# Kernel tuning notes

Hardware: AMD Instinct MI355X
Metric: run time of the kernel (lower is better)

## Reference

```python
"""One inference step of a hybrid flow-matching backbone (Hymba-style parallel head groups:
bidirectional RWKV-7 time mixing + chunked gMLP spatial gating, SwiGLU channel mixer, adaLN
modulation, context as an un-noised prefix sharing the trunk weights).

Inputs:
  x_prompt    (BATCH, SEQ, D_MODEL)          context tokens of new requests (group i)
  x_sample    (DEC_BATCH, DEC_SEQ, D_MODEL)  noisy latent tokens on a GRID_W-wide grid (group ii)
  state_rwkv  (DEC_BATCH, DEPTH, 2, N_HEADS_A, HEAD_A, HEAD_A) cached final context-scan states
              of group (ii) (axis 2: 0 = forward scan, 1 = backward scan; matrix S[v, k])
  c           (DEC_BATCH, D_MODEL)           conditioning vector of the latent requests
  c_ctx       (D_MODEL,)                     learned conditioning vector for context tokens
  + per-layer weights stacked on a leading DEPTH axis.
Outputs (tuple):
  y_prompt        (BATCH, SEQ, D_MODEL)          context stream after the last layer + final RMSNorm
  y_sample        (DEC_BATCH, DEC_SEQ, D_MODEL)  latent stream after the last layer + final RMSNorm
  new_state_rwkv  (BATCH, DEPTH, 2, N_HEADS_A, HEAD_A, HEAD_A) final context-scan states per layer
"""
import jax, jax.numpy as jnp
from jax import lax

D_MODEL = 2048
BATCH = 16
SEQ = 256
DEPTH = 4
DEC_BATCH = 4
DEC_SEQ = 4096

GRID_W = 64
D_MIX = D_MODEL
D_A = D_MIX // 2
HEAD_A = 64
N_HEADS_A = D_A // HEAD_A
D_B = D_MIX - D_A
N_GROUPS_B = 8
HEAD_B = D_B // N_GROUPS_B
CHUNK = 128
DECAY_LORA = 64
A_LORA = 64
GATE_LORA = 160
C_SHIFT = 3 * D_A + DECAY_LORA + A_LORA + GATE_LORA
P_IN = C_SHIFT + 2 * D_B
D_FF = -(-8 * D_MODEL // (3 * 256)) * 256
RMS_EPS = 1e-6
GN_EPS = HEAD_A * 1e-5
LN_EPS = 1e-5
F32 = jnp.float32


def _rmsnorm(x, g):
    xf = x.astype(F32)
    y = xf * lax.rsqrt(jnp.mean(xf * xf, axis=-1, keepdims=True) + RMS_EPS)
    return (y * g).astype(x.dtype)


def _shift_context(p, mu):
    prev = jnp.pad(p[:, :-1], ((0, 0), (1, 0), (0, 0)))
    nxt = jnp.pad(p[:, 1:], ((0, 0), (0, 1), (0, 0)))
    return p + mu[0] * (prev - p) + mu[1] * (nxt - p)


def _shift_grid(p, mu):
    B, T, C = p.shape
    rows = T // GRID_W
    g = p.reshape(B, rows, GRID_W, C)
    left = jnp.pad(g[:, :, :-1], ((0, 0), (0, 0), (1, 0), (0, 0)))
    right = jnp.pad(g[:, :, 1:], ((0, 0), (0, 0), (0, 1), (0, 0)))
    up = jnp.pad(g[:, :-1], ((0, 0), (1, 0), (0, 0), (0, 0)))
    down = jnp.pad(g[:, 1:], ((0, 0), (0, 1), (0, 0), (0, 0)))
    out = g + mu[0] * (left - g) + mu[1] * (right - g) + mu[2] * (up - g) + mu[3] * (down - g)
    return out.reshape(B, T, C)


def _delta_scan(r, w, k, v, aa, bb, s0, reverse):
    xs = tuple(jnp.moveaxis(t, 1, 0) for t in (r, w, k, v, aa, bb))

    def step(S, inp):
        r_t, w_t, k_t, v_t, a_t, b_t = inp
        sa = jnp.einsum('bhvk,bhk->bhv', S, a_t)
        S = S * w_t[:, :, None, :] + sa[..., None] * b_t[:, :, None, :] + v_t[..., None] * k_t[:, :, None, :]
        return S, jnp.einsum('bhvk,bhk->bhv', S, r_t)

    s_fin, ys = lax.scan(step, s0, xs, reverse=reverse)
    return jnp.moveaxis(ys, 0, 1), s_fin


def _group_norm(y, w, b):
    mean = jnp.mean(y, axis=-1, keepdims=True)
    yc = y - mean
    var = jnp.mean(yc * yc, axis=-1, keepdims=True)
    return yc * lax.rsqrt(var + GN_EPS) * w + b


def _rwkv7_bidir(p, s0, lp):
    dtype = p.dtype
    p = p.astype(F32)
    B, T, _ = p.shape
    r, k, v, wd, ad, gd = jnp.split(
        p, [D_A, 2 * D_A, 3 * D_A, 3 * D_A + DECAY_LORA, 3 * D_A + DECAY_LORA + A_LORA], axis=-1)
    heads = lambda t: t.reshape(B, T, N_HEADS_A, HEAD_A)
    kk = heads(k * lp['k_k'])
    kk = kk * lax.rsqrt(jnp.maximum(jnp.sum(kk * kk, axis=-1, keepdims=True), 1e-24))
    gate = jax.nn.sigmoid(gd) @ lp['g2']
    rh, vh = heads(r), heads(v)
    wt = jnp.tanh(wd)
    out = jnp.zeros((B, T, N_HEADS_A, HEAD_A), F32)
    finals = []
    for d in range(2):
        w_log = -jax.nn.softplus(-(lp['w0'][d] + wt @ lp['w2'][d])) - 0.5
        decay = heads(jnp.exp(-jnp.exp(w_log)))
        a = jax.nn.sigmoid(lp['a0'][d] + ad @ lp['a2'][d])
        kd = heads(k * (1.0 + (a - 1.0) * lp['k_a']))
        y, s_fin = _delta_scan(rh, decay, kd, vh, -kk, kk * heads(a),
                               s0[:, d].astype(F32), reverse=(d == 1))
        out = out + _group_norm(y, lp['gn_w'], lp['gn_b']) \
            + jnp.sum(rh * kd * lp['r_k'], axis=-1, keepdims=True) * vh
        finals.append(s_fin)
    o = (out.reshape(B, T, D_A) * gate).astype(dtype)
    return o, jnp.stack(finals, axis=1)


def _chunk_gmlp(p, lp):
    dtype = p.dtype
    B, T, _ = p.shape
    u, v = jnp.split(p, 2, axis=-1)
    v = v.astype(F32).reshape(B, T // CHUNK, CHUNK, N_GROUPS_B, HEAD_B)
    mean = jnp.mean(v, axis=-1, keepdims=True)
    vc = v - mean
    v = vc * lax.rsqrt(jnp.mean(vc * vc, axis=-1, keepdims=True) + LN_EPS) * lp['gmlp_ln_g'] + lp['gmlp_ln_b']
    s = jnp.einsum('gij,bnjgd->bnigd', lp['w_spatial'], v) + lp['b_spatial'].T[:, :, None]
    return (u * s.reshape(B, T, D_B)).astype(dtype)


def _layer(x, mod, s0, shift_fn, lp):
    sh1, sc1, g1, sh2, sc2, g2 = jnp.split(mod, 6, axis=-1)
    h = _rmsnorm(x, lp['norm1_g']) * (1.0 + sc1) + sh1
    p = h @ lp['w_in']
    o_a, s_fin = _rwkv7_bidir(shift_fn(p[..., :C_SHIFT], lp['mu_shift']), s0, lp)
    o_b = _chunk_gmlp(jax.nn.gelu(p[..., C_SHIFT:]), lp)
    x = x + g1 * (jnp.concatenate([o_a, o_b], axis=-1) @ lp['w_out'])
    h = _rmsnorm(x, lp['norm2_g']) * (1.0 + sc2) + sh2
    ff = (jax.nn.silu(h @ lp['w_ffn_gate']) * (h @ lp['w_ffn_up'])) @ lp['w_ffn_down']
    return x + g2 * ff, s_fin


def setup_inputs(seed: int = 0) -> dict:
    key = jax.random.key(seed)
    ks = jax.random.split(key, 32)
    nrm = lambda k, shape, s: jax.random.normal(k, shape, F32) * s
    L = DEPTH
    return {
        'x_prompt': nrm(ks[0], (BATCH, SEQ, D_MODEL), 1.0),
        'x_sample': nrm(ks[1], (DEC_BATCH, DEC_SEQ, D_MODEL), 1.0),
        'state_rwkv': nrm(ks[2], (DEC_BATCH, DEPTH, 2, N_HEADS_A, HEAD_A, HEAD_A), 1.0),
        'c': nrm(ks[3], (DEC_BATCH, D_MODEL), 1.0),
        'c_ctx': nrm(ks[4], (D_MODEL,), 1.0),
        'w_mod': nrm(ks[5], (L, D_MODEL, 6 * D_MODEL), 0.5 * D_MODEL ** -0.5),
        'b_mod': nrm(ks[6], (L, 6 * D_MODEL), 0.02),
        'norm1_g': 1.0 + nrm(ks[7], (L, D_MODEL), 0.05),
        'w_in': nrm(ks[8], (L, D_MODEL, P_IN), D_MODEL ** -0.5),
        'mu_shift': jax.random.uniform(ks[9], (L, 4, C_SHIFT), F32, 0.0, 0.5),
        'w0': jax.random.uniform(ks[10], (L, 2, D_A), F32, -4.0, 1.0),
        'w2': nrm(ks[11], (L, 2, DECAY_LORA, D_A), 0.5 * DECAY_LORA ** -0.5),
        'a0': nrm(ks[12], (L, 2, D_A), 0.5),
        'a2': nrm(ks[13], (L, 2, A_LORA, D_A), 0.5 * A_LORA ** -0.5),
        'g2': nrm(ks[14], (L, GATE_LORA, D_A), GATE_LORA ** -0.5),
        'k_k': 0.85 + nrm(ks[15], (L, D_A), 0.05),
        'k_a': 1.0 + nrm(ks[16], (L, D_A), 0.05),
        'r_k': nrm(ks[17], (L, N_HEADS_A, HEAD_A), 0.1),
        'gn_w': 1.0 + nrm(ks[18], (L, N_HEADS_A, HEAD_A), 0.05),
        'gn_b': nrm(ks[19], (L, N_HEADS_A, HEAD_A), 0.02),
        'gmlp_ln_g': 1.0 + nrm(ks[20], (L, N_GROUPS_B, HEAD_B), 0.05),
        'gmlp_ln_b': nrm(ks[21], (L, N_GROUPS_B, HEAD_B), 0.02),
        'w_spatial': nrm(ks[22], (L, N_GROUPS_B, CHUNK, CHUNK), CHUNK ** -0.5),
        'b_spatial': 1.0 + nrm(ks[23], (L, N_GROUPS_B, CHUNK), 0.05),
        'w_out': nrm(ks[24], (L, D_MIX, D_MODEL), D_MIX ** -0.5),
        'norm2_g': 1.0 + nrm(ks[25], (L, D_MODEL), 0.05),
        'w_ffn_gate': nrm(ks[26], (L, D_MODEL, D_FF), D_MODEL ** -0.5),
        'w_ffn_up': nrm(ks[27], (L, D_MODEL, D_FF), D_MODEL ** -0.5),
        'w_ffn_down': nrm(ks[28], (L, D_FF, D_MODEL), D_FF ** -0.5),
        'final_norm_g': 1.0 + nrm(ks[29], (D_MODEL,), 0.05),
    }


def reference(x_prompt, x_sample, state_rwkv, c, c_ctx, w_mod, b_mod, norm1_g, w_in, mu_shift,
              w0, w2, a0, a2, g2, k_k, k_a, r_k, gn_w, gn_b, gmlp_ln_g, gmlp_ln_b, w_spatial,
              b_spatial, w_out, norm2_g, w_ffn_gate, w_ffn_up, w_ffn_down, final_norm_g):
    x_ctx = x_prompt
    x_lat = x_sample
    s0_ctx = jnp.zeros((x_prompt.shape[0], 2, N_HEADS_A, HEAD_A, HEAD_A), F32)
    ctx_states = []
    for l in range(DEPTH):
        lp = {
            'norm1_g': norm1_g[l], 'w_in': w_in[l], 'mu_shift': mu_shift[l],
            'w0': w0[l], 'w2': w2[l], 'a0': a0[l], 'a2': a2[l], 'g2': g2[l],
            'k_k': k_k[l], 'k_a': k_a[l], 'r_k': r_k[l], 'gn_w': gn_w[l], 'gn_b': gn_b[l],
            'gmlp_ln_g': gmlp_ln_g[l], 'gmlp_ln_b': gmlp_ln_b[l],
            'w_spatial': w_spatial[l], 'b_spatial': b_spatial[l], 'w_out': w_out[l],
            'norm2_g': norm2_g[l], 'w_ffn_gate': w_ffn_gate[l], 'w_ffn_up': w_ffn_up[l],
            'w_ffn_down': w_ffn_down[l],
        }
        mod_ctx = (jax.nn.silu(c_ctx) @ w_mod[l] + b_mod[l])[None, None, :]
        mod_lat = (jax.nn.silu(c) @ w_mod[l] + b_mod[l])[:, None, :]
        x_ctx, s_ctx = _layer(x_ctx, mod_ctx, s0_ctx, _shift_context, lp)
        ctx_states.append(s_ctx)
        x_lat, _ = _layer(x_lat, mod_lat, state_rwkv[:, l], _shift_grid, lp)
    new_state_rwkv = jnp.stack(ctx_states, axis=1).astype(x_prompt.dtype)
    y_prompt = _rmsnorm(x_ctx, final_norm_g)
    y_sample = _rmsnorm(x_lat, final_norm_g)
    return (y_prompt, y_sample, new_state_rwkv)
```

## Files before the change

### kernel.hip

```cpp
#include <hip/hip_runtime.h>
#include <cstdio>
#include <cstdint>

#ifndef PROBE_DUP
#define PROBE_DUP -1
#endif
#ifndef PROBE_SUB
#define PROBE_SUB 0
#endif
#ifndef MK_N_LAUNCHES
#define MK_N_LAUNCHES 1
#endif

namespace pg8 {
#define PG8_LAS __attribute__((address_space(3)))
typedef unsigned short bf16_t;
typedef short bf16x8 __attribute__((ext_vector_type(8)));
typedef float f32x4 __attribute__((ext_vector_type(4)));
typedef unsigned u32x4 __attribute__((ext_vector_type(4)));
constexpr int BM = 256, BK = 64, HALF = 128, HTB = HALF * BK * 2  , STAGE_BYTES = 8 * HTB, NXCD = 8, WGM = 8;

__host__ __device__ __forceinline__ int lds_byte(int r, int c) { const int st = (r >> 4) * 2 + (c >> 5), rr = r & 15, cc = c & 31, ob = rr * 64 + cc * 2; return st * 1024 + (ob ^ (((ob >> 9) & 1) << 5)); }
__host__ __device__ __forceinline__ void stage_rc(int b, int& R, int& C) { const int st = b / 1024, sb = b % 1024, swz = sb ^ (((sb >> 9) & 1) << 5); R = (st >> 1) * 16 + swz / 64; C = (st & 1) * 32 + (swz % 64) / 2; }
__host__ __device__ __forceinline__ int perm32(int rho) { const int n = rho >> 4, i = rho & 15; return 8 * (i >> 2) + 4 * n + (i & 3); }

struct Unit { int pm, pn; };
struct Gemm { const bf16_t* A; const bf16_t* Bt; int M, N, K; };

struct StaticOrder {
    int nM, nN, nwg, G, c;
    __host__ __device__ void init(int M, int N, int G_, int c_) { nM = M / BM; nN = N / BM; nwg = nM * nN; G = G_; c = c_; }
    __host__ __device__ bool next(int i, Unit& u) const {
        const long L = (long)i * G + c; if (L >= nwg) return false;
        int wgid = (int)L; { const int q = nwg / NXCD, r = nwg % NXCD, xcd = wgid % NXCD, off = wgid / NXCD; wgid = (xcd < r ? xcd * (q + 1) : r * (q + 1) + (xcd - r) * q) + off; }
        const int nig = WGM * nN, gid = wgid / nig, fm = gid * WGM, gsz = (nM - fm) < WGM ? (nM - fm) : WGM;
        u.pm = fm + ((wgid % nig) % gsz); u.pn = (wgid % nig) / gsz; return true;
    }
    __device__ __forceinline__ void a_ready(const Unit&) const {}
    __device__ __forceinline__ void done(const Unit&) const {}
};

__device__ __forceinline__ unsigned cvt_pk_bf16(float lo, float hi) { unsigned r; asm volatile("v_cvt_pk_bf16_f32 %0, %1, %2" : "=v"(r) : "v"(lo), "v"(hi)); return r; }

template <class Epi, class Sched, bool ALIGN_EPI = false, bool SP2 = false>
__device__ __forceinline__ void gemm_phase(PG8_LAS unsigned char* lds, const Gemm g, const Sched& S, const Epi& E, int wid) {
    asm volatile("" : "+s"(wid)); int lane; asm volatile("v_mbcnt_lo_u32_b32 %0, -1, 0\n\tv_mbcnt_hi_u32_b32 %0, -1, %0" : "=v"(lane));
    const int tid = wid * 64 + lane, wr = wid >> 2, wc = wid & 3, fr = lane & 15, fq = lane >> 4;
    const int K = g.K, nt = K / BK;
    unsigned voffA[2], voffB[2];
#pragma unroll
    for (int i = 0; i < 2; ++i) { int R, C; stage_rc(tid * 16 + i * 8192, R, C); const int Rb = Epi::PERM ? ((R & ~31) + perm32(R & 31)) : R;
        voffA[i] = (unsigned)(R * K + C) * 2u; voffB[i] = (unsigned)(Rb * K + C) * 2u; }
    const size_t kstep = (size_t)(BK * 2);
    const size_t hstep = (size_t)HALF * K * 2;
    const size_t tstep = 2 * hstep;
    const unsigned ldsw = (unsigned)wid * 1024u;
    const int aoff = lds_byte(wr * 64 + fr, fq * 8), boff = lds_byte(wc * 32 + fr, fq * 8);
#define PG8_SA(b, h) (((b) * 2 + (h)) * HTB)
#define PG8_SB(b, h) ((4 + (b) * 2 + (h)) * HTB)
#define PG8_STAGE(bufoff, gbase, voff) do { _Pragma("unroll") for (int _i = 0; _i < 2; ++_i) \
        __builtin_amdgcn_global_load_lds((const unsigned*)((const char*)(gbase) + (voff)[_i]), (PG8_LAS unsigned*)(lds + (bufoff) + ldsw + _i * 8192), 16, 0, 0); } while (0)
#define PG8_LDA(dst, b, h) do { _Pragma("unroll") for (int m = 0; m < 4; ++m) _Pragma("unroll") for (int k = 0; k < 2; ++k) dst[m][k] = *(const PG8_LAS bf16x8*)(lds + PG8_SA(b, h) + aoff + m * 2048 + k * 1024); } while (0)
#define PG8_LDB(dst, b, h) do { _Pragma("unroll") for (int n = 0; n < 2; ++n) _Pragma("unroll") for (int k = 0; k < 2; ++k) dst[n][k] = *(const PG8_LAS bf16x8*)(lds + PG8_SB(b, h) + boff + n * 2048 + k * 1024); } while (0)
#define PG8_MMA(ai, bj, At, Bt) do { __builtin_amdgcn_s_setprio(1); _Pragma("unroll") for (int m = 0; m < 4; ++m) _Pragma("unroll") for (int n = 0; n < 2; ++n) _Pragma("unroll") for (int k = 0; k < 2; ++k) \
        acc[ai][bj][m][n] = __builtin_amdgcn_mfma_f32_16x16x32_bf16(Bt[n][k], At[m][k], acc[ai][bj][m][n], 0, 0, 0); __builtin_amdgcn_s_setprio(0); } while (0)
#define PG8_WAIT_V(n) asm volatile("s_waitcnt vmcnt(" #n ")" ::: "memory")
#define PG8_WAIT_L(n) asm volatile("s_waitcnt lgkmcnt(" #n ")" ::: "memory")
#define PG8_BAR __builtin_amdgcn_s_barrier()
#define PG8_SCHED __builtin_amdgcn_sched_barrier(0)
    Unit cur, nxt; int ui = 0;
    if (!S.next(0, cur)) return;
    f32x4 acc[2][2][4][2];
#pragma unroll
    for (int a = 0; a < 2; ++a)
#pragma unroll
        for (int b = 0; b < 2; ++b)
#pragma unroll
            for (int m = 0; m < 4; ++m)
#pragma unroll
                for (int n = 0; n < 2; ++n) acc[a][b][m][n] = (f32x4){0.f, 0.f, 0.f, 0.f};
    bf16x8 At[4][2], B0[2][2], B1[2][2];
    const char* cA = (const char*)g.A + (size_t)cur.pm * tstep; const char* cB = (const char*)g.Bt + (size_t)cur.pn * tstep;
    S.a_ready(cur);
    if constexpr (SP2) {
        PG8_STAGE(PG8_SB(0, 0), cB, voffB); PG8_STAGE(PG8_SB(0, 1), cB + hstep, voffB); PG8_STAGE(PG8_SA(0, 0), cA, voffA); PG8_STAGE(PG8_SA(0, 1), cA + hstep, voffA);
        if (wr == 1) PG8_BAR;
        PG8_WAIT_V(2); PG8_BAR;
        PG8_STAGE(PG8_SB(1, 0), cB + kstep, voffB); PG8_STAGE(PG8_SA(1, 0), cA + kstep, voffA); PG8_STAGE(PG8_SB(1, 1), cB + hstep + kstep, voffB);
        PG8_WAIT_V(6); PG8_BAR;
    } else {
        PG8_STAGE(PG8_SB(0, 0), cB, voffB); PG8_STAGE(PG8_SA(0, 0), cA, voffA); PG8_STAGE(PG8_SB(0, 1), cB + hstep, voffB); PG8_STAGE(PG8_SA(0, 1), cA + hstep, voffA);
        if (wr == 1) PG8_BAR;
        PG8_WAIT_V(4); PG8_BAR;
        PG8_STAGE(PG8_SB(1, 0), cB + kstep, voffB); PG8_STAGE(PG8_SA(1, 0), cA + kstep, voffA); PG8_STAGE(PG8_SB(1, 1), cB + hstep + kstep, voffB);
        PG8_WAIT_V(6); PG8_BAR;
    }
    for (;;) {
        const bool has_next = S.next(ui + 1, nxt);
        const char* nA = has_next ? (const char*)g.A + (size_t)nxt.pm * tstep : cA; const char* nB = has_next ? (const char*)g.Bt + (size_t)nxt.pn * tstep : cB;
        for (int t = 0; t < nt; t += 2) {
            const bool last = (t == nt - 2);
            const char* a1 = cA + (size_t)(t + 1) * kstep;
            const char* a2 = last ? nA : cA + (size_t)(t + 2) * kstep; const char* b2 = last ? nB : cB + (size_t)(t + 2) * kstep;
            const char* a3 = a2 + kstep; const char* b3 = b2 + kstep;
            if (last && has_next) S.a_ready(nxt);
            if constexpr (SP2) {
            PG8_LDB(B0, 0, 0); PG8_LDB(B1, 0, 1); PG8_SCHED; PG8_LDA(At, 0, 0); PG8_STAGE(PG8_SA(1, 1), a1 + hstep, voffA);
            PG8_WAIT_V(8); PG8_WAIT_L(0); PG8_BAR; PG8_MMA(0, 0, At, B0); PG8_MMA(0, 1, At, B1); PG8_BAR; PG8_SCHED;
            PG8_LDA(At, 0, 1); PG8_STAGE(PG8_SB(0, 0), b2, voffB); PG8_STAGE(PG8_SB(0, 1), b2 + hstep, voffB); PG8_STAGE(PG8_SA(0, 0), a2, voffA);
            PG8_WAIT_V(8); PG8_WAIT_L(0); PG8_BAR; PG8_MMA(1, 0, At, B0); PG8_MMA(1, 1, At, B1); PG8_BAR; PG8_SCHED;
            PG8_LDB(B0, 1, 0); PG8_LDB(B1, 1, 1); PG8_SCHED; PG8_LDA(At, 1, 0); PG8_STAGE(PG8_SA(0, 1), a2 + hstep, voffA);
            PG8_WAIT_V(8); PG8_WAIT_L(0); PG8_BAR; PG8_MMA(0, 0, At, B0); PG8_MMA(0, 1, At, B1); PG8_BAR; PG8_SCHED;
            PG8_LDA(At, 1, 1); PG8_STAGE(PG8_SB(1, 0), b3, voffB); PG8_STAGE(PG8_SB(1, 1), b3 + hstep, voffB); PG8_STAGE(PG8_SA(1, 0), a3, voffA);
            PG8_WAIT_V(8); PG8_WAIT_L(0); PG8_BAR; PG8_MMA(1, 0, At, B0); PG8_MMA(1, 1, At, B1); PG8_BAR; PG8_SCHED;
            } else {
            PG8_LDB(B0, 0, 0); PG8_SCHED; PG8_LDA(At, 0, 0); PG8_STAGE(PG8_SA(1, 1), a1 + hstep, voffA);
            PG8_WAIT_L(8); PG8_BAR; PG8_WAIT_L(0); PG8_MMA(0, 0, At, B0); PG8_BAR; PG8_SCHED;
            PG8_LDB(B1, 0, 1); PG8_STAGE(PG8_SB(0, 0), b2, voffB);
            PG8_BAR; PG8_WAIT_L(0); PG8_MMA(0, 1, At, B1); PG8_BAR;
            PG8_LDA(At, 0, 1); PG8_STAGE(PG8_SA(0, 0), a2, voffA);
            PG8_BAR; PG8_WAIT_L(0); PG8_MMA(1, 0, At, B0); PG8_BAR; PG8_SCHED;
            PG8_STAGE(PG8_SB(0, 1), b2 + hstep, voffB);
            PG8_WAIT_V(6); PG8_BAR; PG8_MMA(1, 1, At, B1); PG8_BAR;
            PG8_LDB(B0, 1, 0); PG8_SCHED; PG8_LDA(At, 1, 0); PG8_STAGE(PG8_SA(0, 1), a2 + hstep, voffA);
            PG8_WAIT_L(8); PG8_BAR; PG8_WAIT_L(0); PG8_MMA(0, 0, At, B0); PG8_BAR; PG8_SCHED;
            PG8_LDB(B1, 1, 1); PG8_STAGE(PG8_SB(1, 0), b3, voffB);
            PG8_BAR; PG8_WAIT_L(0); PG8_MMA(0, 1, At, B1); PG8_BAR;
            PG8_LDA(At, 1, 1); PG8_STAGE(PG8_SA(1, 0), a3, voffA);
            PG8_BAR; PG8_WAIT_L(0); PG8_MMA(1, 0, At, B0); PG8_BAR; PG8_SCHED;
            PG8_STAGE(PG8_SB(1, 1), b3 + hstep, voffB);
            PG8_WAIT_V(6); PG8_BAR; PG8_MMA(1, 1, At, B1); PG8_BAR;
            }
        }
        if constexpr (ALIGN_EPI) { if (wr == 0) PG8_BAR; }
        E(acc, cur, wr, wc, fr, fq); S.done(cur);
        if (!has_next) break;
#pragma unroll
        for (int a = 0; a < 2; ++a)
#pragma unroll
            for (int b = 0; b < 2; ++b)
#pragma unroll
                for (int m = 0; m < 4; ++m)
#pragma unroll
                    for (int n = 0; n < 2; ++n) acc[a][b][m][n] = (f32x4){0.f, 0.f, 0.f, 0.f};
        cur = nxt; cA = nA; cB = nB; ++ui;
        if constexpr (ALIGN_EPI) { if (wr == 1) PG8_BAR; }
    }
    PG8_WAIT_V(0);
    if constexpr (!ALIGN_EPI) { if (wr == 0) PG8_BAR; }
    PG8_BAR;
#undef PG8_SA
#undef PG8_SB
#undef PG8_STAGE
#undef PG8_LDA
#undef PG8_LDB
#undef PG8_MMA
#undef PG8_WAIT_V
#undef PG8_WAIT_L
#undef PG8_BAR
#undef PG8_SCHED
}
}

constexpr int NWAVES = 8;
constexpr int D = 2048, MCTX = 4096, MLAT = 16384, M = MCTX + MLAT, NL = 4;
constexpr int DA = 1024, NH = 16, DB = 1024, NG = 8, HB = 128;
constexpr int LW = 64, LAA = 64, LGT = 160;
constexpr int CSH = 3 * DA + LW + LAA + LGT;
constexpr int PIN = CSH + 2 * DB;
constexpr int PINP = 5632;
constexpr int DFF = 5632, NGU = 2 * DFF;
constexpr int MODW = 6 * D;
constexpr float RMS_EPS = 1e-6f, GN_EPS = 64.0f * 1e-5f, LN_EPS = 1e-5f;

constexpr size_t MiB = 1u << 20;
constexpr size_t WS_CTL = 0, CTL_ZERO_BYTES = 1 * MiB;
constexpr size_t WS_MOD = 1 * MiB;
constexpr size_t WS_W2T = 2 * MiB;
constexpr size_t WS_A2T = 3 * MiB;
constexpr size_t WS_G2T = 4 * MiB;
constexpr size_t WS_WSP = 6 * MiB;
constexpr size_t WS_BONUS = 7 * MiB;
constexpr size_t SZ_WIN = (size_t)PINP * D * 2, SZ_WOUT = (size_t)D * D * 2, SZ_WGU = (size_t)NGU * D * 2, SZ_WD = (size_t)D * DFF * 2;
constexpr size_t WS_WIN = 16 * MiB;
constexpr size_t WS_WOUT = WS_WIN + NL * SZ_WIN;
constexpr size_t WS_WGU = WS_WOUT + NL * SZ_WOUT;
constexpr size_t WS_WD = WS_WGU + NL * SZ_WGU;
constexpr size_t WS_H = WS_WD + NL * SZ_WD;
constexpr size_t WS_O = WS_H + (size_t)M * D * 2;
constexpr size_t WS_P = WS_O + (size_t)M * D * 2;
constexpr size_t WS_PS = WS_P + (size_t)M * PINP * 2;
constexpr size_t SZ_T16 = (size_t)M * DA * 2;
constexpr size_t WS_GATE = WS_PS + (size_t)M * CSH * 2;
constexpr size_t SZ_CH = (size_t)(M / 64) * NH * 2 * 8192;
constexpr size_t WS_PST = WS_GATE + SZ_T16;
constexpr size_t WS_NCT = WS_PST + SZ_CH;
constexpr size_t WS_PYT = WS_NCT + SZ_CH;
constexpr size_t WS_QYT = WS_PYT + SZ_CH;
constexpr size_t WS_VTG = WS_QYT + SZ_CH;
constexpr size_t WS_SC = WS_VTG + SZ_CH;
constexpr size_t WS_END1 = WS_SC + SZ_CH;
constexpr size_t WS_HID = WS_GATE;
constexpr size_t WS_END = WS_END1 > WS_HID + (size_t)M * DFF * 2 ? WS_END1 : WS_HID + (size_t)M * DFF * 2;
constexpr int CW_BAR = 4096;

constexpr int RING_BYTES = 131072;
constexpr int LDSCTL_OFF = 15 * 9216, MISC_OFF = LDSCTL_OFF + 320;
constexpr int LDS_BYTES = 147456;

#define GAS __attribute__((address_space(1)))
#define LAS __attribute__((address_space(3)))
typedef unsigned short bf16;
typedef float f32x4 __attribute__((ext_vector_type(4)));
typedef float f32x2 __attribute__((ext_vector_type(2)));
typedef short bf16x8 __attribute__((ext_vector_type(8)));
typedef unsigned u32x4 __attribute__((ext_vector_type(4)));
typedef unsigned u32x2 __attribute__((ext_vector_type(2)));
#define LDS_WAIT() asm volatile("s_waitcnt lgkmcnt(0)" ::: "memory")
#define VM_WAIT() asm volatile("s_waitcnt vmcnt(0)" ::: "memory")
__device__ __forceinline__ unsigned f2bf(float f) { unsigned u = __builtin_bit_cast(unsigned, f); return (u + 0x7fffu + ((u >> 16) & 1u)) >> 16; }
typedef __bf16 bf16x2_t __attribute__((ext_vector_type(2)));
__device__ __forceinline__ unsigned pk2(float lo, float hi) { return __builtin_bit_cast(unsigned, __builtin_convertvector((f32x2){lo, hi}, bf16x2_t)); }
__device__ __forceinline__ float bf2f(unsigned short b) { return __uint_as_float(((unsigned)b) << 16); }
__device__ __forceinline__ void unpack8(const u32x4 q, float (&f)[8]) {
    f[0] = __uint_as_float(q.x << 16); f[1] = __uint_as_float(q.x & 0xffff0000u); f[2] = __uint_as_float(q.y << 16); f[3] = __uint_as_float(q.y & 0xffff0000u);
    f[4] = __uint_as_float(q.z << 16); f[5] = __uint_as_float(q.z & 0xffff0000u); f[6] = __uint_as_float(q.w << 16); f[7] = __uint_as_float(q.w & 0xffff0000u); }
__device__ __forceinline__ u32x4 pack8(const float (&f)[8]) { u32x4 o; o.x = pk2(f[0], f[1]); o.y = pk2(f[2], f[3]); o.z = pk2(f[4], f[5]); o.w = pk2(f[6], f[7]); return o; }
__device__ __forceinline__ float fsigmoid(float x) { return __builtin_amdgcn_rcpf(1.0f + __expf(-x)); }
__device__ __forceinline__ float ftanh(float x) { return 1.0f - 2.0f * __builtin_amdgcn_rcpf(1.0f + __expf(2.0f * x)); }
__device__ __forceinline__ float gelu_tanh(float x) { const float u = 1.5957691216057308f * (x + 0.044715f * x * x * x); return x * __builtin_amdgcn_rcpf(1.0f + __expf(-u)); }
__device__ __forceinline__ int hw_lane() { int l; asm volatile("v_mbcnt_lo_u32_b32 %0, -1, 0\n\tv_mbcnt_hi_u32_b32 %0, -1, %0" : "=v"(l)); return l; }
#define SHX(v, X) __int_as_float(__builtin_amdgcn_ds_bpermute((lane ^ (X)) << 2, __float_as_int(v)))
#define WAVE_SUM(v) do { v += SHX(v, 1); v += SHX(v, 2); v += SHX(v, 4); v += SHX(v, 8); v += SHX(v, 16); v += SHX(v, 32); } while (0)

#define PH_LOCALS(F) int wave = (F).wave; asm volatile("" : "+s"(wave)); const int lane = hw_lane(); const int tid = wave * 64 + lane; \
    int bx = (F).bx, G = (F).G; asm volatile("" : "+s"(bx), "+s"(G)); (void)lane; (void)tid;
#define PH_LAYER(l) asm volatile("" : "+s"(l))

#define XB_TMO      128
#define XB_XCNT(j)  (256  + 64 * (j))
#define XB_XSUB(j)  (1280 + 64 * (j))
#define XB_XGEN(j)  (2304 + 64 * (j))
#define XB_TOP      3328
#define XB_TOPGEN   3392
#define XCD_BAR_WORDS 3456
#define XB_SPIN_CAP (1u << 18)

__device__ __forceinline__ unsigned xb_ld(unsigned* p)              { return __hip_atomic_load(p, __ATOMIC_RELAXED, __HIP_MEMORY_SCOPE_AGENT); }
__device__ __forceinline__ unsigned xb_add(unsigned* p, unsigned v) { return __hip_atomic_fetch_add(p, v, __ATOMIC_RELAXED, __HIP_MEMORY_SCOPE_AGENT); }
__device__ __forceinline__ unsigned xb_xcc_id() { return (unsigned)__builtin_amdgcn_s_getreg((3 << 11) | 20) & 0xFu; }
#define XB_SPIN(cond, bar) do { unsigned _sp = 0; while (cond) { __builtin_amdgcn_s_sleep(1); \
    if ((++_sp & 255u) == 0u) { if (xb_ld(&(bar)[XB_TMO])) break; if (_sp > XB_SPIN_CAP) { atomicAdd(&(bar)[XB_TMO], 1u); break; } } } } while (0)

struct XcdBarrier {
    unsigned* bar; unsigned x;
    volatile LAS unsigned* st;
};
__device__ __forceinline__ XcdBarrier xcd_barrier_post(unsigned* bar, volatile LAS unsigned* st) {
    XcdBarrier b; b.bar = bar; b.x = xb_xcc_id(); b.st = st;
    if (threadIdx.x == 0) (void)xb_add(&bar[XB_XCNT(b.x)], 1u);
    return b;
}
__device__ __forceinline__ void xcd_barrier_complete(unsigned* bar, unsigned x, unsigned& nloc, unsigned& nx) {
    const unsigned G = gridDim.x * gridDim.y * gridDim.z;
    unsigned sum, cnt, mine, sp = 0u;
    for (;;) {
        sum = 0u; cnt = 0u; mine = 0u;
#pragma unroll
        for (unsigned j = 0; j < 16; ++j) { const unsigned c = xb_ld(&bar[XB_XCNT(j)]); sum += c; cnt += (c > 0u) ? 1u : 0u; mine = (j == x) ? c : mine; }
        if (sum == G) break;
        __builtin_amdgcn_s_sleep(1);
        if ((++sp & 255u) == 0u) { if (xb_ld(&bar[XB_TMO])) break; if (sp > XB_SPIN_CAP) { atomicAdd(&bar[XB_TMO], 1u); break; } }
    }
    nloc = mine > 0u ? mine : 1u; nx = cnt > 0u ? cnt : 1u;
}
__device__ __forceinline__ void xcd_barrier(const XcdBarrier& b) {
    asm volatile("s_waitcnt vmcnt(0)" ::: "memory");
    __syncthreads();
    if (threadIdx.x == 0) {
        unsigned* bar = b.bar;
        __builtin_amdgcn_s_waitcnt(0);
        unsigned nloc = b.st[0], nx = b.st[1];
        if (nloc == 0u) { xcd_barrier_complete(bar, b.x, nloc, nx); b.st[0] = nloc; b.st[1] = nx; }
        const unsigned old = xb_add(&bar[XB_XSUB(b.x)], 1u);
        const unsigned gen = old / nloc;
        if (old + 1u == (gen + 1u) * nloc) {
            __builtin_amdgcn_fence(__ATOMIC_RELEASE, "agent");
            asm volatile("s_waitcnt vmcnt(0)" ::: "memory");
            const unsigned og = xb_add(&bar[XB_TOP], 1u);
            const unsigned tg = og / nx;
            if (og + 1u == (tg + 1u) * nx) xb_add(&bar[XB_TOPGEN], 1u);
            else XB_SPIN(xb_ld(&bar[XB_TOPGEN]) == tg, bar);
            __builtin_amdgcn_fence(__ATOMIC_ACQUIRE, "agent");
            xb_add(&bar[XB_XGEN(b.x)], 1u);
            asm volatile("s_waitcnt vmcnt(0)" ::: "memory");
        } else {
            XB_SPIN(xb_ld(&bar[XB_XGEN(b.x)]) == gen, bar);
            __builtin_amdgcn_fence(__ATOMIC_ACQUIRE, "agent");
            asm volatile("s_waitcnt vmcnt(0)" ::: "memory");
        }
    }
    __syncthreads();
}

struct Args {
    const float* in[30];
    float* out; unsigned char* ws;
    int ph_lo, ph_hi, li, pad;
};
enum { I_XP = 0, I_XS, I_STATE, I_C, I_CCTX, I_WMOD, I_BMOD, I_N1G, I_WIN, I_MU, I_W0, I_W2, I_A0, I_A2, I_G2, I_KK, I_KA, I_RK, I_GNW, I_GNB, I_LNG, I_LNB, I_WSP, I_BSP, I_WOUT, I_N2G, I_WG, I_WU, I_WD, I_FNG };

struct Frame {
    LAS unsigned char* lds;
    int tid, lane, wave, G, bx;
    const float* const* in;
    float* out; unsigned char* ws;
};

struct EpiP {
    static constexpr bool PERM = true, AFTER_DRAIN = false;
    bf16* O; int ldc; int gelu_from;
    __device__ __forceinline__ void operator()(const f32x4 (&acc)[2][2][4][2], const pg8::Unit& u, int wr, int wc, int fr, int fq) const {
        const int row0 = u.pm * 256 + wr * 64 + fr, col0 = u.pn * 256 + wc * 32 + 8 * fq;
#pragma unroll
        for (int ai = 0; ai < 2; ++ai)
#pragma unroll
            for (int m = 0; m < 4; ++m) { bf16* rowp = O + (size_t)(row0 + ai * 128 + m * 16) * ldc + col0;
#pragma unroll
                for (int bj = 0; bj < 2; ++bj) { f32x4 v0 = acc[ai][bj][m][0], v1 = acc[ai][bj][m][1];
                    if (col0 + bj * 128 >= gelu_from) {
#pragma unroll
                        for (int j = 0; j < 4; ++j) { v0[j] = gelu_tanh(v0[j]); v1[j] = gelu_tanh(v1[j]); } }
                    u32x4 w; w.x = pg8::cvt_pk_bf16(v0[0], v0[1]); w.y = pg8::cvt_pk_bf16(v0[2], v0[3]); w.z = pg8::cvt_pk_bf16(v1[0], v1[1]); w.w = pg8::cvt_pk_bf16(v1[2], v1[3]);
                    *(u32x4*)(rowp + bj * 128) = w; } }
    }
};
struct EpiRes {
    static constexpr bool PERM = false, AFTER_DRAIN = false;
    const float* xlo; const float* xhi; float* xout; const float* modl; int goff;
    __device__ __forceinline__ void operator()(const f32x4 (&acc)[2][2][4][2], const pg8::Unit& u, int wr, int wc, int fr, int fq) const {
        const int pm = u.pm; const int midx = pm < 16 ? 0 : 1 + ((pm - 16) >> 4);
        const float* gv = modl + (size_t)midx * MODW + goff;
        const float* base = pm < 16 ? xlo + (size_t)pm * 256 * D : xhi + (size_t)(pm - 16) * 256 * D;
        float* ob = xout + (size_t)pm * 256 * D;
        const int col0 = u.pn * 256 + wc * 32 + 4 * fq;
        f32x4 gvv[2][2];
#pragma unroll
        for (int bj = 0; bj < 2; ++bj)
#pragma unroll
            for (int n = 0; n < 2; ++n) gvv[bj][n] = *(const f32x4*)(gv + col0 + bj * 128 + n * 16);
#pragma unroll
        for (int ai = 0; ai < 2; ++ai)
#pragma unroll
            for (int m = 0; m < 4; ++m) { const size_t off = (size_t)(ai * 128 + wr * 64 + m * 16 + fr) * D + col0;
#pragma unroll
                for (int bj = 0; bj < 2; ++bj)
#pragma unroll
                    for (int n = 0; n < 2; ++n) { const f32x4 xo = *(const f32x4*)(base + off + bj * 128 + n * 16);
                        *(f32x4*)(ob + off + bj * 128 + n * 16) = xo + gvv[bj][n] * acc[ai][bj][m][n]; }
                if (m & 1) asm volatile("" ::: "memory"); }
    }
};
struct EpiSwi {
    static constexpr bool PERM = true, AFTER_DRAIN = false;
    bf16* O; int ldc;
    __device__ __forceinline__ void operator()(const f32x4 (&acc)[2][2][4][2], const pg8::Unit& u, int wr, int wc, int fr, int fq) const {
        const int row0 = u.pm * 256 + wr * 64 + fr, col0 = u.pn * 128 + wc * 32 + 8 * fq;
#pragma unroll
        for (int ai = 0; ai < 2; ++ai)
#pragma unroll
            for (int m = 0; m < 4; ++m) { bf16* rowp = O + (size_t)(row0 + ai * 128 + m * 16) * ldc + col0;
                float h[8];
#pragma unroll
                for (int n = 0; n < 2; ++n)
#pragma unroll
                    for (int j = 0; j < 4; ++j) { const float gt = acc[ai][0][m][n][j], up = acc[ai][1][m][n][j]; h[n * 4 + j] = gt * fsigmoid(gt) * up; }
                u32x4 w; w.x = pg8::cvt_pk_bf16(h[0], h[1]); w.y = pg8::cvt_pk_bf16(h[2], h[3]); w.z = pg8::cvt_pk_bf16(h[4], h[5]); w.w = pg8::cvt_pk_bf16(h[6], h[7]);
                *(u32x4*)rowp = w; }
    }
};

template <int MAP>
__device__ __forceinline__ void tr_item(const float* W, int K, int N, bf16* WT, LAS float* scr, int item, int lane) {
    const int nblk = N / 32, kb = item / nblk, nb = item % nblk, k0 = 64 * kb, n0 = 32 * nb;
#pragma unroll 8
    for (int i = 0; i < 32; ++i) { const int kk = 2 * i + (lane >> 5); scr[kk * 33 + (lane & 31)] = W[(size_t)(k0 + kk) * N + n0 + (lane & 31)]; }
    LDS_WAIT(); asm volatile("" ::: "memory");
    const int c = lane & 7;
#pragma unroll
    for (int j = 0; j < 4; ++j) { const int n = (lane >> 3) + 8 * j; const LAS float* s = scr + (8 * c) * 33 + n;
        u32x4 o; o.x = pk2(s[0 * 33], s[1 * 33]); o.y = pk2(s[2 * 33], s[3 * 33]); o.z = pk2(s[4 * 33], s[5 * 33]); o.w = pk2(s[6 * 33], s[7 * 33]);
        const int nn = n0 + n; const int orow = MAP == 0 ? nn : (256 * (nn >> 7) + (nn & 127) + (MAP == 2 ? 128 : 0));
        *(u32x4*)(WT + (size_t)orow * K + k0 + 8 * c) = o; }
    LDS_WAIT(); asm volatile("" ::: "memory");
}
__device__ __forceinline__ void p0_prologue(Frame& F) {
    PH_LOCALS(F);
    LAS float* scr = (LAS float*)(F.lds + wave * 16384);
    const int gw = bx * NWAVES + wave, NGW = G * NWAVES;
    constexpr int I_IN = (D / 64) * (PIN / 32), I_OUT = (D / 64) * (D / 32), I_GU = (D / 64) * (DFF / 32), I_DN = (DFF / 64) * (D / 32);
    constexpr int PL = I_IN + I_OUT + 2 * I_GU + I_DN;
    for (int it = gw; it < NL * PL; it += NGW) {
        const int l = it / PL; int r = it % PL;
        if (r < I_IN) { tr_item<0>(F.in[I_WIN] + (size_t)l * D * PIN, D, PIN, (bf16*)(F.ws + WS_WIN + l * SZ_WIN), scr, r, lane); continue; } r -= I_IN;
        if (r < I_OUT) { tr_item<0>(F.in[I_WOUT] + (size_t)l * D * D, D, D, (bf16*)(F.ws + WS_WOUT + l * SZ_WOUT), scr, r, lane); continue; } r -= I_OUT;
        if (r < I_GU) { tr_item<1>(F.in[I_WG] + (size_t)l * D * DFF, D, DFF, (bf16*)(F.ws + WS_WGU + l * SZ_WGU), scr, r, lane); continue; } r -= I_GU;
        if (r < I_GU) { tr_item<2>(F.in[I_WU] + (size_t)l * D * DFF, D, DFF, (bf16*)(F.ws + WS_WGU + l * SZ_WGU), scr, r, lane); continue; } r -= I_GU;
        tr_item<0>(F.in[I_WD] + (size_t)l * DFF * D, DFF, D, (bf16*)(F.ws + WS_WD + l * SZ_WD), scr, r, lane);
    }
    const int gt = bx * 512 + tid, NGT = G * 512;
    { constexpr int PADV = (PINP - PIN) * D * 2 / 16;
      for (int i = gt; i < NL * PADV; i += NGT) { const int l = i / PADV, r = i % PADV; ((u32x4*)(F.ws + WS_WIN + l * SZ_WIN + (size_t)PIN * D * 2))[r] = (u32x4){0u, 0u, 0u, 0u}; } }
    { bf16* w2t = (bf16*)(F.ws + WS_W2T); bf16* a2t = (bf16*)(F.ws + WS_A2T); bf16* g2t = (bf16*)(F.ws + WS_G2T); bf16* wsp = (bf16*)(F.ws + WS_WSP);
      for (int i = gt; i < NL * 2 * 1024 * 64; i += NGT) { const int k = i & 63, n = (i >> 6) & 1023, ld = i >> 16;
          w2t[i] = (bf16)f2bf(F.in[I_W2][((size_t)ld * 64 + k) * 1024 + n]); a2t[i] = (bf16)f2bf(F.in[I_A2][((size_t)ld * 64 + k) * 1024 + n]); }
      for (int i = gt; i < NL * 1024 * 160; i += NGT) { const int k = i % 160, n = (i / 160) & 1023, l = i / (160 * 1024);
          g2t[i] = (bf16)f2bf(F.in[I_G2][((size_t)l * 160 + k) * 1024 + n]); }
      for (int i = gt; i < NL * 8 * 128 * 128; i += NGT) wsp[i] = (bf16)f2bf(F.in[I_WSP][i]); }
    __syncthreads();
    { LAS float* sv = (LAS float*)F.lds;
      LAS float* red = (LAS float*)(F.lds + 40960);
      for (int i = tid; i < 5 * D; i += 512) { const int r = i / D, k = i % D; const float c = r == 0 ? F.in[I_CCTX][k] : F.in[I_C][(r - 1) * D + k]; sv[i] = c * fsigmoid(c); }
      __syncthreads();
      float* mod = (float*)(F.ws + WS_MOD);
      const int c4 = tid & 15, kg = tid >> 4;
      for (int item = bx; item < NL * (MODW / 64); item += G) {
          const int l = item / (MODW / 64), n0 = (item % (MODW / 64)) * 64;
          const float* W = F.in[I_WMOD] + (size_t)l * D * MODW + n0 + 4 * c4;
          f32x4 a[5];
#pragma unroll
          for (int r = 0; r < 5; ++r) a[r] = (f32x4){0.f, 0.f, 0.f, 0.f};
#pragma unroll 4
          for (int i = 0; i < 64; ++i) { const int k = i * 32 + kg; const f32x4 w = *(const f32x4*)(W + (size_t)k * MODW);
#pragma unroll
              for (int r = 0; r < 5; ++r) a[r] += w * sv[r * D + k]; }
#pragma unroll
          for (int r = 0; r < 5; ++r) *(LAS f32x4*)(red + (kg * 5 + r) * 64 + 4 * c4) = a[r];
          __syncthreads();
          if (tid < 320) { const int r = tid >> 6, n = tid & 63; float s = 0.f;
#pragma unroll 8
              for (int g = 0; g < 32; ++g) s += red[(g * 5 + r) * 64 + n];
              mod[((size_t)l * 5 + r) * MODW + n0 + n] = s + F.in[I_BMOD][(size_t)l * MODW + n0 + n]; }
          __syncthreads();
      } }
}

__device__ __forceinline__ void p_adaln(Frame& F, int l, int which, const float* xlo, const float* xhi) {
    PH_LOCALS(F); PH_LAYER(l);
    const int gw = bx * NWAVES + wave, NGW = G * NWAVES;
    const float* ng = (which == 0 ? F.in[I_N1G] : F.in[I_N2G]) + (size_t)l * D;
    const int shoff = which == 0 ? 0 : 3 * D, scoff = shoff + D;
    const float* mod = (const float*)(F.ws + WS_MOD);
    bf16* H = (bf16*)(F.ws + WS_H);
    for (int row = gw; row < M; row += NGW) {
        const float* xr = row < MCTX ? xlo + (size_t)row * D : xhi + (size_t)(row - MCTX) * D;
        const int midx = row < MCTX ? 0 : 1 + ((row - MCTX) >> 12);
        const float* md = mod + ((size_t)l * 5 + midx) * MODW;
        f32x4 v[8]; float ss = 0.f;
#pragma unroll
        for (int j = 0; j < 8; ++j) { v[j] = *(const f32x4*)(xr + 4 * lane + 256 * j); ss += (v[j].x * v[j].x + v[j].y * v[j].y) + (v[j].z * v[j].z + v[j].w * v[j].w); }
        WAVE_SUM(ss); const float rstd = 1.0f / sqrtf(ss * (1.0f / D) + RMS_EPS);
#pragma unroll
        for (int j = 0; j < 8; ++j) { const int c = 4 * lane + 256 * j;
            const f32x4 g4 = *(const f32x4*)(ng + c), sc = *(const f32x4*)(md + scoff + c), sh = *(const f32x4*)(md + shoff + c);
            const f32x4 o = v[j] * rstd * g4 * (sc + 1.0f) + sh;
            u32x2 w; w.x = pk2(o.x, o.y); w.y = pk2(o.z, o.w);
            *(u32x2*)(H + (size_t)row * D + c) = w; }
    }
}

__device__ __forceinline__ void load_shifted8(const bf16* P, const float* mu, int row, int col, float (&o)[8]) {
    float g[8]; unpack8(*(const u32x4*)(P + (size_t)row * PINP + col), g);
    float a[8];
#pragma unroll
    for (int j = 0; j < 8; ++j) a[j] = g[j];
    int nrow[4]; bool has[4]; int nn;
    if (row < MCTX) { const int t = row & 255; nn = 2; nrow[0] = row - 1; has[0] = t > 0; nrow[1] = row + 1; has[1] = t < 255; nrow[2] = row; has[2] = false; nrow[3] = row; has[3] = false; }
    else { const int t = (row - MCTX) & 4095, gc = t & 63, gr = t >> 6; nn = 4;
        nrow[0] = row - 1; has[0] = gc > 0; nrow[1] = row + 1; has[1] = gc < 63; nrow[2] = row - 64; has[2] = gr > 0; nrow[3] = row + 64; has[3] = gr < 63; }
#pragma unroll
    for (int q = 0; q < 4; ++q) {
        if (q < nn) {
            float nb[8];
            if (has[q]) unpack8(*(const u32x4*)(P + (size_t)nrow[q] * PINP + col), nb);
            else {
#pragma unroll
                for (int j = 0; j < 8; ++j) nb[j] = 0.f; }
            const f32x4 m0 = *(const f32x4*)(mu + q * CSH + col), m1 = *(const f32x4*)(mu + q * CSH + col + 4);
#pragma unroll
            for (int j = 0; j < 4; ++j) { a[j] += m0[j] * (nb[j] - g[j]); a[4 + j] += m1[j] * (nb[4 + j] - g[4 + j]); }
        }
    }
#pragma unroll
    for (int j = 0; j < 8; ++j) o[j] = a[j];
}
__device__ __forceinline__ void p_shift(Frame& F, int l) {
    PH_LOCALS(F); PH_LAYER(l);
    const bf16* P = (const bf16*)(F.ws + WS_P); bf16* PS = (bf16*)(F.ws + WS_PS);
    const float* mu = F.in[I_MU] + (size_t)l * 4 * CSH;
    constexpr int CG = CSH / 8;
    const int rpw = (M + G - 1) / G, rbeg = bx * rpw, rend = (rbeg + rpw < M) ? rbeg + rpw : M;
    if (tid < CG) {
        const int col = tid * 8; const int act = (col >= 3 * DA && col < 3 * DA + LW) ? 1 : (col >= 3 * DA + LW + LAA ? 2 : 0);
        f32x4 m[4][2];
#pragma unroll
        for (int q = 0; q < 4; ++q) { m[q][0] = *(const f32x4*)(mu + q * CSH + col); m[q][1] = *(const f32x4*)(mu + q * CSH + col + 4); }
        for (int r0 = rbeg; r0 < rend; r0 += 4) {
#pragma unroll
            for (int u = 0; u < 4; ++u) { const int row = r0 + u; if (row < rend) {
                const bf16* pc = P + (size_t)row * PINP + col;
                int nrow[4]; bool has[4]; int nn;
                if (row < MCTX) { const int t = row & 255; nn = 2; nrow[0] = -1; has[0] = t > 0; nrow[1] = 1; has[1] = t < 255; nrow[2] = 0; has[2] = false; nrow[3] = 0; has[3] = false; }
                else { const int t = (row - MCTX) & 4095, gc = t & 63, gr = t >> 6; nn = 4; nrow[0] = -1; has[0] = gc > 0; nrow[1] = 1; has[1] = gc < 63; nrow[2] = -64; has[2] = gr > 0; nrow[3] = 64; has[3] = gr < 63; }
                u32x4 raw[5]; raw[0] = *(const u32x4*)pc;
#pragma unroll
                for (int q = 0; q < 4; ++q) raw[1 + q] = (q < nn && has[q]) ? *(const u32x4*)(pc + (ptrdiff_t)nrow[q] * PINP) : (u32x4){0u, 0u, 0u, 0u};
                float g[8], a[8]; unpack8(raw[0], g);
#pragma unroll
                for (int jx = 0; jx < 8; ++jx) a[jx] = g[jx];
#pragma unroll
                for (int q = 0; q < 4; ++q) if (q < nn) { float nb[8]; unpack8(raw[1 + q], nb);
#pragma unroll
                    for (int jx = 0; jx < 4; ++jx) { a[jx] += m[q][0][jx] * (nb[jx] - g[jx]); a[4 + jx] += m[q][1][jx] * (nb[4 + jx] - g[4 + jx]); } }
                if (act == 1) {
#pragma unroll
                    for (int jx = 0; jx < 8; ++jx) a[jx] = ftanh(a[jx]); }
                else if (act == 2) {
#pragma unroll
                    for (int jx = 0; jx < 8; ++jx) a[jx] = fsigmoid(a[jx]); }
                *(u32x4*)(PS + (size_t)row * CSH + col) = pack8(a); } }
        }
    }
}

#define F4Z ((f32x4){0.f, 0.f, 0.f, 0.f})
__device__ __forceinline__ u32x2 pk4(const f32x4 a) { u32x2 w; w.x = pk2(a[0], a[1]); w.y = pk2(a[2], a[3]); return w; }
#define LBAR() do { asm volatile("s_waitcnt lgkmcnt(0)" ::: "memory"); __builtin_amdgcn_s_barrier(); asm volatile("" ::: "memory"); } while (0)
constexpr int VTS = 136;
typedef short s16x4g __attribute__((ext_vector_type(4)));
__device__ __forceinline__ bf16x8 frag_tr_ld(const LAS bf16* X, int ld, int kbase, int c0, int fr, int fq) {
    const LAS bf16* p = X + (kbase + 8 * fq + (fr >> 2)) * ld + c0 + 4 * (fr & 3);
    const s16x4g lo = __builtin_amdgcn_ds_read_tr16_b64_v4i16((LAS s16x4g*)p);
    const s16x4g hi = __builtin_amdgcn_ds_read_tr16_b64_v4i16((LAS s16x4g*)(p + 4 * ld));
    return (bf16x8){lo[0], lo[1], lo[2], lo[3], hi[0], hi[1], hi[2], hi[3]};
}
__device__ __forceinline__ void p_gmlp(Frame& F, int l) {
    PH_LOCALS(F); PH_LAYER(l);
    const bf16* P = (const bf16*)(F.ws + WS_P); bf16* O = (bf16*)(F.ws + WS_O);
    const bf16* wsp = (const bf16*)(F.ws + WS_WSP) + (size_t)l * 8 * 128 * 128;
    LAS bf16* VN = (LAS bf16*)F.lds;
    LAS bf16* ST = (LAS bf16*)(F.lds + 34816);
    const int fr = lane & 15, fq = lane >> 4;
    constexpr int NIT = (M / 128) * NG;
    const int jrow = tid >> 2, q4 = tid & 3;
    u32x4 pvv[4];
#define GM_ISSUE(item_) do { const bf16* src_ = P + (size_t)(((item_) >> 3) * 128 + jrow) * PINP + CSH + DB + 128 * ((item_) & 7) + 32 * q4; \
        _Pragma("unroll") for (int i_ = 0; i_ < 4; ++i_) pvv[i_] = *(const u32x4*)(src_ + 8 * i_); } while (0)
    if (bx < NIT) GM_ISSUE(bx);
    for (int item = bx; item < NIT; item += G) {
        const int cb = item >> 3, g = item & 7, R0 = cb * 128;
        u32x4 pu[4]; { const bf16* up = P + (size_t)(R0 + jrow) * PINP + CSH + 128 * g + 32 * q4;
#pragma unroll
            for (int i = 0; i < 4; ++i) pu[i] = *(const u32x4*)(up + 8 * i); }
        bf16x8 bw[4]; { const bf16* wa = wsp + ((size_t)g * 128 + 16 * wave + fr) * 128 + 8 * fq;
#pragma unroll
            for (int ks = 0; ks < 4; ++ks) bw[ks] = *(const bf16x8*)(wa + 32 * ks); }
        const float bsp = F.in[I_BSP][((size_t)l * 8 + g) * 128 + jrow];
        { float v[32];
#pragma unroll
          for (int i = 0; i < 4; ++i) { float f[8]; unpack8(pvv[i], f);
#pragma unroll
              for (int jj = 0; jj < 8; ++jj) v[8 * i + jj] = f[jj]; }
          float s = 0.f;
#pragma unroll
          for (int i = 0; i < 32; ++i) s += v[i];
          s += SHX(s, 1); s += SHX(s, 2);
          const float mean = s * (1.0f / 128.0f); float qq = 0.f;
#pragma unroll
          for (int i = 0; i < 32; ++i) { v[i] -= mean; qq += v[i] * v[i]; }
          qq += SHX(qq, 1); qq += SHX(qq, 2);
          const float rstd = 1.0f / sqrtf(qq * (1.0f / 128.0f) + LN_EPS);
          const float* lg = F.in[I_LNG] + ((size_t)l * 8 + g) * 128 + 32 * q4; const float* lb = F.in[I_LNB] + ((size_t)l * 8 + g) * 128 + 32 * q4;
#pragma unroll
          for (int i = 0; i < 4; ++i) { float o[8]; const f32x4 g0 = *(const f32x4*)(lg + 8 * i), g1 = *(const f32x4*)(lg + 8 * i + 4), b0 = *(const f32x4*)(lb + 8 * i), b1 = *(const f32x4*)(lb + 8 * i + 4);
#pragma unroll
              for (int jj = 0; jj < 4; ++jj) { o[jj] = v[8 * i + jj] * rstd * g0[jj] + b0[jj]; o[4 + jj] = v[8 * i + 4 + jj] * rstd * g1[jj] + b1[jj]; }
              *(LAS u32x4*)(VN + jrow * VTS + 32 * q4 + 8 * i) = pack8(o); } }
        if (item + G < NIT) GM_ISSUE(item + G);
        LBAR();
#pragma unroll
        for (int mt = 0; mt < 8; ++mt) { f32x4 acc = F4Z;
#pragma unroll
            for (int ks = 0; ks < 4; ++ks) acc = __builtin_amdgcn_mfma_f32_16x16x32_bf16(frag_tr_ld(VN, VTS, 32 * ks, 16 * mt, fr, fq), bw[ks], acc, 0, 0, 0);
            *(LAS u32x2*)(ST + (16 * wave + fr) * VTS + 16 * mt + 4 * fq) = pk4(acc); }
        LBAR();
        { bf16* op = O + (size_t)(R0 + jrow) * D + DA + 128 * g + 32 * q4;
#pragma unroll
          for (int i = 0; i < 4; ++i) { float sv[8], uv[8], o[8]; unpack8(*(const LAS u32x4*)(ST + jrow * VTS + 32 * q4 + 8 * i), sv); unpack8(pu[i], uv);
#pragma unroll
              for (int jj = 0; jj < 8; ++jj) o[jj] = uv[jj] * (sv[jj] + bsp);
              *(u32x4*)(op + 8 * i) = pack8(o); } }
    }
    LBAR();
#undef GM_ISSUE
}

constexpr int T16B = 9216, LD16 = 72, LD32 = 68;
#define SLOT(i) ((LAS bf16*)(lds + (i) * T16B))
#define SLOTF(i) ((LAS float*)(lds + (i) * T16B))
template <int NK>
__device__ __forceinline__ f32x4 tile_mm(const LAS bf16* A, int lda, const LAS bf16* B, int ldb, int fr, int fq, f32x4 acc) {
#pragma unroll
    for (int ks = 0; ks < NK; ++ks) { const bf16x8 a = *(const LAS bf16x8*)(A + fr * lda + 8 * fq + 32 * ks); const bf16x8 b = *(const LAS bf16x8*)(B + fr * ldb + 8 * fq + 32 * ks);
        acc = __builtin_amdgcn_mfma_f32_16x16x32_bf16(a, b, acc, 0, 0, 0); }
    return acc;
}
__device__ __forceinline__ void st_nat(LAS bf16* dst, int n0, int m0, int fr, int fq, const f32x4 a) { *(LAS u32x2*)(dst + (n0 + fr) * LD16 + m0 + 4 * fq) = pk4(a); }
__device__ __forceinline__ void st_rm(LAS bf16* dst, int n0, int m0, int fr, int fq, const f32x4 a) {
#pragma unroll
    for (int r = 0; r < 4; ++r) dst[(m0 + 4 * fq + r) * LD16 + n0 + fr] = (bf16)f2bf(a[r]); }
__device__ __forceinline__ f32x4 ld4bf(const LAS bf16* p) { const u32x2 w = *(const LAS u32x2*)p; return (f32x4){__uint_as_float(w.x << 16), __uint_as_float(w.x & 0xffff0000u), __uint_as_float(w.y << 16), __uint_as_float(w.y & 0xffff0000u)}; }

typedef short s16x4 __attribute__((ext_vector_type(4)));
__device__ __forceinline__ bf16x8 frag_tr(const LAS bf16* X, int kbase, int c0, int fr, int fq) {
    const LAS bf16* p = X + (kbase + 8 * fq + (fr >> 2)) * LD16 + c0 + 4 * (fr & 3);
    const s16x4 lo = __builtin_amdgcn_ds_read_tr16_b64_v4i16((LAS s16x4*)p);
    const s16x4 hi = __builtin_amdgcn_ds_read_tr16_b64_v4i16((LAS s16x4*)(p + 4 * LD16));
    return (bf16x8){lo[0], lo[1], lo[2], lo[3], hi[0], hi[1], hi[2], hi[3]};
}
__device__ __forceinline__ bf16x8 frag_rm(const LAS bf16* X, int r0, int ks, int fr, int fq) { return *(const LAS bf16x8*)(X + (r0 + fr) * LD16 + 8 * fq + 32 * ks); }
__device__ __forceinline__ f32x4 mm2(const bf16x8 (&a)[2], const bf16x8 (&b)[2], f32x4 acc) {
    acc = __builtin_amdgcn_mfma_f32_16x16x32_bf16(a[0], b[0], acc, 0, 0, 0); return __builtin_amdgcn_mfma_f32_16x16x32_bf16(a[1], b[1], acc, 0, 0, 0); }
__device__ __forceinline__ bf16x8 as_frag(const u32x4 q) { return __builtin_bit_cast(bf16x8, q); }

__device__ __forceinline__ void p_chunkA(Frame& F, int l) {
    PH_LOCALS(F); PH_LAYER(l);
    LAS unsigned char* lds = F.lds;
    const int lane0 = lane, lane00 = lane;
#define STG int lane_ = lane0; asm volatile("" : "+v"(lane_)); const int lane = lane_, fr = lane_ & 15, fq = lane_ >> 4, tid = wave * 64 + lane_, mt = wave >> 1, m0 = 16 * mt, np = (wave & 1) * 2; \
    (void)lane; (void)fr; (void)fq; (void)tid; (void)mt; (void)m0; (void)np;
    const bf16* PS = (const bf16*)(F.ws + WS_PS);
    const bf16* w2t = (const bf16*)(F.ws + WS_W2T) + (size_t)l * 2 * 1024 * 64;
    const bf16* a2t = (const bf16*)(F.ws + WS_A2T) + (size_t)l * 2 * 1024 * 64;
    const bf16* g2t = (const bf16*)(F.ws + WS_G2T) + (size_t)l * 1024 * 160;
    bf16* GATE = (bf16*)(F.ws + WS_GATE); float* BONUS = (float*)(F.ws + WS_BONUS);
    LAS float* gC = (LAS float*)(lds + 14 * T16B);
    LAS float* BT = (LAS float*)(lds + 14 * T16B + 256);
    u32x4 pf_w[2], pf_a[2], pf_g[5], pf_r, pf_k, pf_v; bf16x8 Bg[2][5], Bw[2][2], Ba[2][2]; float biw[2], bia[2];
#define CA_ISSUE(item_, d_) do { const int ci_ = (item_) >> 4, h_ = (item_) & 15, R0_ = ci_ * 64; int lane0 = lane00; asm volatile("" : "+v"(lane0)); \
        const bf16* arow_ = PS + (size_t)(R0_ + 16 * (wave >> 1) + (lane0 & 15)) * CSH + 3 * DA + 8 * (lane0 >> 4); \
        pf_w[0] = *(const u32x4*)arow_; pf_w[1] = *(const u32x4*)(arow_ + 32); pf_a[0] = *(const u32x4*)(arow_ + 64); pf_a[1] = *(const u32x4*)(arow_ + 96); \
        if ((d_) == 0) { _Pragma("unroll") for (int ks_ = 0; ks_ < 5; ++ks_) { pf_g[ks_] = *(const u32x4*)(arow_ + 128 + 32 * ks_); \
            _Pragma("unroll") for (int nn_ = 0; nn_ < 2; ++nn_) Bg[nn_][ks_] = *(const bf16x8*)(g2t + (size_t)(64 * h_ + 16 * ((wave & 1) * 2 + nn_) + (lane0 & 15)) * 160 + 8 * (lane0 >> 4) + 32 * ks_); } } \
        _Pragma("unroll") for (int nn_ = 0; nn_ < 2; ++nn_) { const int n_ = 64 * h_ + 16 * ((wave & 1) * 2 + nn_) + (lane0 & 15); \
            biw[nn_] = F.in[I_W0][((size_t)l * 2 + (d_)) * DA + n_]; bia[nn_] = F.in[I_A0][((size_t)l * 2 + (d_)) * DA + n_]; \
            _Pragma("unroll") for (int ks_ = 0; ks_ < 2; ++ks_) { Bw[nn_][ks_] = *(const bf16x8*)(w2t + ((size_t)(d_) * 1024 + n_) * 64 + 8 * (lane0 >> 4) + 32 * ks_); Ba[nn_][ks_] = *(const bf16x8*)(a2t + ((size_t)(d_) * 1024 + n_) * 64 + 8 * (lane0 >> 4) + 32 * ks_); } } \
        const int tid_ = wave * 64 + lane0, tau_ = tid_ >> 3, pos_ = (d_) ? 63 - tau_ : tau_; const bf16* rrow_ = PS + (size_t)(R0_ + pos_) * CSH + 64 * h_ + (tid_ & 7) * 8; \
        pf_r = *(const u32x4*)rrow_; pf_k = *(const u32x4*)(rrow_ + DA); pf_v = *(const u32x4*)(rrow_ + 2 * DA); } while (0)
    if (bx < (M / 64) * NH) CA_ISSUE(bx, 0);
    int hcur = -1;
    LAS float* HC = (LAS float*)(lds + 14 * T16B + 1280);
    for (int item = bx; item < (M / 64) * NH; item += G) {
        const int ci = item >> 4, h = item & 15, R0 = ci * 64;
        if (h != hcur) { hcur = h;
            LBAR();
            { const int t_ = wave * 64 + lane0; if (t_ < 192) { const int w_ = t_ >> 6, c_ = t_ & 63; HC[t_] = (w_ == 0 ? F.in[I_KK] : (w_ == 1 ? F.in[I_KA] : F.in[I_RK]))[(size_t)l * DA + 64 * h + c_]; } } }
        for (int d = 0; d < 2; ++d) {
            const size_t qi = ((size_t)ci * 16 + h) * 2 + d;
            const bf16x8 cBw[2][2] = {{Bw[0][0], Bw[0][1]}, {Bw[1][0], Bw[1][1]}}, cBa[2][2] = {{Ba[0][0], Ba[0][1]}, {Ba[1][0], Ba[1][1]}}; const float cbw[2] = {biw[0], biw[1]}, cba[2] = {bia[0], bia[1]};
            u32x4 cw[2] = {pf_w[0], pf_w[1]}, ca[2] = {pf_a[0], pf_a[1]}, cg[5] = {pf_g[0], pf_g[1], pf_g[2], pf_g[3], pf_g[4]}; const u32x4 cr = pf_r, ck = pf_k, cv = pf_v;
            for (int repA = 0; repA < (PROBE_SUB == 1 ? 2 : 1); ++repA) {
            { STG; LAS float* AL = SLOTF(5); LAS float* LW = SLOTF(7);
              bf16x8 aw[2], aa[2];
#pragma unroll
              for (int ks = 0; ks < 2; ++ks) { aw[ks] = as_frag(cw[ks]); aa[ks] = as_frag(ca[ks]); }
#pragma unroll
              for (int nn = 0; nn < 2; ++nn) { const int nl = 16 * (np + nn) + fr, n = 64 * h + nl;
                  const f32x4 accw = mm2(aw, cBw[nn], F4Z), acca = mm2(aa, cBa[nn], F4Z);
                  const float biasw = cbw[nn], biasa = cba[nn]; (void)n;
                  float lw[4], c[4];
#pragma unroll
                  for (int r = 0; r < 4; ++r) lw[r] = -0.6065306597126334f * fsigmoid(biasw + accw[r]);
                  if (d == 0) { c[0] = lw[0]; c[1] = c[0] + lw[1]; c[2] = c[1] + lw[2]; c[3] = c[2] + lw[3]; }
                  else { c[3] = lw[3]; c[2] = c[3] + lw[2]; c[1] = c[2] + lw[1]; c[0] = c[1] + lw[0]; }
                  const float tot = d == 0 ? c[3] : c[0];
                  const float t1 = SHX(tot, 16), t2 = SHX(tot, 32), t3 = SHX(tot, 48);
                  float off = 0.f;
                  { const int q1 = fq ^ 1, q2 = fq ^ 2, q3 = fq ^ 3;
                    off += (d ? q1 > fq : q1 < fq) ? t1 : 0.f; off += (d ? q2 > fq : q2 < fq) ? t2 : 0.f; off += (d ? q3 > fq : q3 < fq) ? t3 : 0.f; }
#pragma unroll
                  for (int r = 0; r < 4; ++r) { const int pos = m0 + 4 * fq + r, tau = d ? 63 - pos : pos;
                      LW[tau * LD32 + nl] = c[r] + off; AL[tau * LD32 + nl] = fsigmoid(biasa + acca[r]); }
                  if (fq == 0) BT[(d ? 3 - mt : mt) * 64 + nl] = (tot + t1) + (t2 + t3); }
              if (d == 0) {
                  bf16x8 ag[5];
#pragma unroll
                  for (int ks = 0; ks < 5; ++ks) ag[ks] = as_frag(cg[ks]);
#pragma unroll
                  for (int nn = 0; nn < 2; ++nn) { const int n = 64 * h + 16 * (np + nn) + fr; f32x4 acc = F4Z;
#pragma unroll
                      for (int ks = 0; ks < 5; ++ks) acc = __builtin_amdgcn_mfma_f32_16x16x32_bf16(ag[ks], Bg[nn][ks], acc, 0, 0, 0);
#pragma unroll
                      for (int r = 0; r < 4; ++r) GATE[(size_t)(R0 + m0 + 4 * fq + r) * DA + n] = (bf16)f2bf(acc[r]); } } }
            LBAR();
            { STG; const LAS float* AL = SLOTF(5); const LAS float* LW = SLOTF(7);
              const int tau = tid >> 3, c8 = (tid & 7) * 8, pos = d ? 63 - tau : tau, row = R0 + pos, chn = 64 * h + c8, blk = tau >> 4;
              float r[8], k[8], v[8];
              unpack8(cr, r); unpack8(ck, k); const u32x4 vraw = cv; unpack8(vraw, v);
              float offb[8], totC[8];
#pragma unroll
              for (int j = 0; j < 8; ++j) { offb[j] = 0.f; totC[j] = 0.f; }
#pragma unroll
              for (int b = 0; b < 4; ++b) { const f32x4 x0 = *(const LAS f32x4*)(BT + b * 64 + c8), x1 = *(const LAS f32x4*)(BT + b * 64 + c8 + 4);
#pragma unroll
                  for (int j = 0; j < 4; ++j) { totC[j] += x0[j]; totC[4 + j] += x1[j]; if (b < blk) { offb[j] += x0[j]; offb[4 + j] += x1[j]; } } }
              float kk[8], ss = 0.f, ckk[8], cka[8], crk[8];
#pragma unroll
              for (int j = 0; j < 8; ++j) { ckk[j] = HC[c8 + j]; cka[j] = HC[64 + c8 + j]; crk[j] = HC[128 + c8 + j]; }
#pragma unroll
              for (int j = 0; j < 8; ++j) { kk[j] = k[j] * ckk[j]; ss += kk[j] * kk[j]; }
              ss += SHX(ss, 1); ss += SHX(ss, 2); ss += SHX(ss, 4);
              const float rn = 1.0f / sqrtf(fmaxf(ss, 1e-24f));
              float alv[8], csv[8], csm[8];
              { const f32x4 a0 = *(const LAS f32x4*)(AL + tau * LD32 + c8), a1 = *(const LAS f32x4*)(AL + tau * LD32 + c8 + 4), c0 = *(const LAS f32x4*)(LW + tau * LD32 + c8), c1 = *(const LAS f32x4*)(LW + tau * LD32 + c8 + 4);
                const int tm = (tau & 15) ? tau - 1 : tau; const f32x4 e0 = *(const LAS f32x4*)(LW + tm * LD32 + c8), e1 = *(const LAS f32x4*)(LW + tm * LD32 + c8 + 4);
#pragma unroll
                for (int j = 0; j < 4; ++j) { alv[j] = a0[j]; alv[4 + j] = a1[j]; csv[j] = c0[j] + offb[j]; csv[4 + j] = c1[j] + offb[4 + j];
                    csm[j] = (tau & 15) ? e0[j] + offb[j] : offb[j]; csm[4 + j] = (tau & 15) ? e1[j] + offb[4 + j] : offb[4 + j]; } }
              float at[8], rt[8], bt[8], kt[8], bh[8], kh[8], bon = 0.f;
#pragma unroll
              for (int j = 0; j < 8; ++j) { const float al = alv[j], cs = csv[j], csC = totC[j];
                  const float kkn = kk[j] * rn, kd = k[j] * (1.0f + (al - 1.0f) * cka[j]), bb = kkn * al;
                  bon += r[j] * kd * crk[j];
                  const float encs = __expf(-cs), eh = __expf(csC - cs);
                  at[j] = -__expf(csm[j]) * kkn; rt[j] = __expf(cs) * r[j]; bt[j] = encs * bb; kt[j] = encs * kd; bh[j] = eh * bb; kh[j] = eh * kd;
                  if (tau == 63) gC[c8 + j] = __expf(csC); }
              *(LAS u32x4*)(SLOT(0) + tau * LD16 + c8) = pack8(at); *(LAS u32x4*)(SLOT(1) + tau * LD16 + c8) = pack8(rt);
              *(LAS u32x4*)(SLOT(2) + tau * LD16 + c8) = pack8(bt); *(LAS u32x4*)(SLOT(3) + tau * LD16 + c8) = pack8(kt);
              *(LAS u32x4*)(SLOT(4) + tau * LD16 + c8) = pack8(bh); *(LAS u32x4*)(SLOT(9) + tau * LD16 + c8) = pack8(kh);
              *(LAS u32x4*)(SLOT(10) + tau * LD16 + c8) = vraw;
              bon += SHX(bon, 1); bon += SHX(bon, 2); bon += SHX(bon, 4);
              if ((tid & 7) == 0) BONUS[((size_t)d * M + row) * NH + h] = bon; }
            LBAR();
            }
            { const int nitem = d == 0 ? item : item + G, nd = d ^ 1; if (nitem < (M / 64) * NH) CA_ISSUE(nitem, nd); }
            for (int repB = 0; repB < (PROBE_SUB == 2 ? 2 : 1); ++repB) {
            { STG; bf16x8 aB[2], aA[2], aK[2];
#pragma unroll
              for (int ks = 0; ks < 2; ++ks) { aB[ks] = frag_rm(SLOT(2), m0, ks, fr, fq); aA[ks] = frag_rm(SLOT(0), m0, ks, fr, fq); aK[ks] = frag_rm(SLOT(3), m0, ks, fr, fq); }
#pragma unroll
              for (int nn = 0; nn < 2; ++nn) { const int n0 = 16 * (np + nn), n = n0 + fr; bf16x8 bA[2], bB[2], bK[2], bR[2];
#pragma unroll
                  for (int ks = 0; ks < 2; ++ks) { bA[ks] = frag_rm(SLOT(0), n0, ks, fr, fq); bB[ks] = frag_rm(SLOT(2), n0, ks, fr, fq); bK[ks] = frag_rm(SLOT(3), n0, ks, fr, fq); bR[ks] = frag_rm(SLOT(1), n0, ks, fr, fq); }
                  f32x4 p0 = mm2(aB, bA, F4Z), p1 = mm2(aA, bB, F4Z), p2 = mm2(aA, bK, F4Z), p3 = mm2(aB, bR, F4Z), p4 = mm2(aK, bR, F4Z), t0;
#pragma unroll
                  for (int r = 0; r < 4; ++r) { const int m = m0 + 4 * fq + r;
                      p0[r] = m < n ? p0[r] : 0.f; p1[r] = n < m ? p1[r] : 0.f; p2[r] = n < m ? p2[r] : 0.f; p3[r] = m <= n ? p3[r] : 0.f; p4[r] = m <= n ? p4[r] : 0.f;
                      t0[r] = p1[r] + (m == n ? 1.0f : 0.f); }
                  st_nat(SLOT(5), n0, m0, fr, fq, p0); st_nat(SLOT(6), n0, m0, fr, fq, p1); st_nat(SLOT(7), n0, m0, fr, fq, t0);
                  st_nat(SLOT(8), n0, m0, fr, fq, p2); st_nat(SLOT(11), n0, m0, fr, fq, p3); st_nat(SLOT(12), n0, m0, fr, fq, p4); } }
            LBAR();
            { STG; bf16x8 aR[2], aT[2];
#pragma unroll
              for (int ks = 0; ks < 2; ++ks) { aR[ks] = frag_rm(SLOT(6), m0, ks, fr, fq); aT[ks] = frag_rm(SLOT(5), m0, ks, fr, fq); }
#pragma unroll
              for (int nn = 0; nn < 2; ++nn) { const int n0 = 16 * (np + nn); bf16x8 bT[2], bR[2];
#pragma unroll
                  for (int ks = 0; ks < 2; ++ks) { bT[ks] = frag_rm(SLOT(5), n0, ks, fr, fq); bR[ks] = frag_rm(SLOT(6), n0, ks, fr, fq); }
                  st_nat(SLOT(3), n0, m0, fr, fq, mm2(aR, bT, F4Z)); st_nat(SLOT(2), n0, m0, fr, fq, mm2(aT, bR, F4Z)); } }
            LBAR();
#pragma unroll
            for (int kq = 1; kq <= 5; ++kq) {
                STG; const int pin_rm = (kq & 1) ? 2 : 6, pin_t = (kq & 1) ? 3 : 5, pout_rm = (kq & 1) ? 6 : 2, pout_t = (kq & 1) ? 5 : 3, tin = (kq & 1) ? 7 : 13, tout = (kq & 1) ? 13 : 7;
                bf16x8 aPT[2], aPR[2];
#pragma unroll
                for (int ks = 0; ks < 2; ++ks) { aPT[ks] = frag_rm(SLOT(pin_t), m0, ks, fr, fq); aPR[ks] = frag_rm(SLOT(pin_rm), m0, ks, fr, fq); }
#pragma unroll
                for (int nn = 0; nn < 2; ++nn) { const int n0 = 16 * (np + nn); bf16x8 bT[2], bPT[2], bPR[2];
#pragma unroll
                    for (int ks = 0; ks < 2; ++ks) { bT[ks] = frag_rm(SLOT(tin), n0, ks, fr, fq); bPT[ks] = frag_rm(SLOT(pin_t), n0, ks, fr, fq); bPR[ks] = frag_rm(SLOT(pin_rm), n0, ks, fr, fq); }
                    st_nat(SLOT(tout), n0, m0, fr, fq, mm2(aPT, bT, ld4bf(SLOT(tin) + (n0 + fr) * LD16 + m0 + 4 * fq)));
                    if (kq < 5) { st_nat(SLOT(pout_t), n0, m0, fr, fq, mm2(aPR, bPT, F4Z)); st_nat(SLOT(pout_rm), n0, m0, fr, fq, mm2(aPT, bPR, F4Z)); } }
                LBAR();
            }
            { STG; const int xt = wave, n0 = 16 * (xt & 3); bf16x8 b[2];
              if (xt < 4) { b[0] = frag_rm(SLOT(11), n0, 0, fr, fq); b[1] = frag_rm(SLOT(11), n0, 1, fr, fq); }
              else { b[0] = frag_tr(SLOT(4), 0, n0, fr, fq); b[1] = frag_tr(SLOT(4), 32, n0, fr, fq); }
#pragma unroll
              for (int mm = 0; mm < 4; ++mm) { bf16x8 a[2] = {frag_rm(SLOT(13), 16 * mm, 0, fr, fq), frag_rm(SLOT(13), 16 * mm, 1, fr, fq)};
                  st_nat(xt < 4 ? SLOT(5) : SLOT(6), n0, 16 * mm, fr, fq, mm2(a, b, F4Z)); } }
            LBAR();
            }
            for (int repC = 0; repC < (PROBE_SUB == 3 ? 2 : 1); ++repC) {
            { STG; bf16x8 aAt[2] = {frag_tr(SLOT(0), 0, m0, fr, fq), frag_tr(SLOT(0), 32, m0, fr, fq)}, aAk[2] = {frag_rm(SLOT(8), m0, 0, fr, fq), frag_rm(SLOT(8), m0, 1, fr, fq)};
              bf16* pyt = (bf16*)(F.ws + WS_PYT) + qi * 4096; bf16* qyt = (bf16*)(F.ws + WS_QYT) + qi * 4096; bf16* pst = (bf16*)(F.ws + WS_PST) + qi * 4096;
#pragma unroll
              for (int nn = 0; nn < 2; ++nn) { const int n0 = 16 * (np + nn), n = n0 + fr, mb = m0 + 4 * fq;
                  bf16x8 bRb[2] = {frag_rm(SLOT(5), n0, 0, fr, fq), frag_rm(SLOT(5), n0, 1, fr, fq)}, bBh[2] = {frag_rm(SLOT(6), n0, 0, fr, fq), frag_rm(SLOT(6), n0, 1, fr, fq)};
                  const f32x4 py = mm2(aAt, bRb, ld4bf(SLOT(1) + n * LD16 + mb)), qy = mm2(aAk, bRb, ld4bf(SLOT(12) + n * LD16 + mb));
                  f32x4 psi, qsi;
#pragma unroll
                  for (int r = 0; r < 4; ++r) { psi[r] = (mb + r == n) ? gC[n] : 0.f; qsi[r] = bf2f(SLOT(9)[(mb + r) * LD16 + n]); }
                  const f32x4 ps = mm2(aAt, bBh, psi), qs = mm2(aAk, bBh, qsi);
                  *(u32x2*)(pyt + n * 64 + mb) = pk4(py); *(u32x2*)(qyt + n * 64 + mb) = pk4(qy); *(u32x2*)(pst + n * 64 + mb) = pk4(ps);
                  st_nat(SLOT(2), n0, m0, fr, fq, qs); } }
            LBAR();
            { STG; bf16* nct = (bf16*)(F.ws + WS_NCT) + qi * 4096; bf16* vtg = (bf16*)(F.ws + WS_VTG) + qi * 4096;
              bf16x8 a[2] = {frag_rm(SLOT(2), m0, 0, fr, fq), frag_rm(SLOT(2), m0, 1, fr, fq)};
#pragma unroll
              for (int nn = 0; nn < 2; ++nn) { const int n0 = 16 * (np + nn); bf16x8 b[2] = {frag_tr(SLOT(10), 0, n0, fr, fq), frag_tr(SLOT(10), 32, n0, fr, fq)};
                  *(u32x2*)(nct + (n0 + fr) * 64 + m0 + 4 * fq) = pk4(mm2(a, b, F4Z));
                  if (mt == 0) { *(bf16x8*)(vtg + (n0 + fr) * 64 + 8 * fq) = b[0]; *(bf16x8*)(vtg + (n0 + fr) * 64 + 32 + 8 * fq) = b[1]; } } }
            LBAR();
            }
        }
    }
#undef STG
#undef CA_ISSUE
}

__device__ __forceinline__ void p_chunkB(Frame& F, int l) {
    PH_LOCALS(F); PH_LAYER(l);
    const int fr = lane & 15, fq = lane >> 4;
    LAS bf16* Sl = (LAS bf16*)(F.lds + wave * 2304);
    const bf16* PST = (const bf16*)(F.ws + WS_PST); const bf16* NCT = (const bf16*)(F.ws + WS_NCT); bf16* SC = (bf16*)(F.ws + WS_SC);
    for (int t = bx + G * wave; t < 2560; t += G * NWAVES) {
        const bool lat = t < 512; const int tt = lat ? t : t - 512; const int chain = tt >> 2, vb = tt & 3;
        const int b = chain >> 5, h = (chain >> 1) & 15, d = chain & 1;
        const int cb = lat ? 64 + b * 64 : b * 4, NC = lat ? 64 : 4;
        f32x4 S[4];
        if (lat) { const float* src = F.in[I_STATE] + ((((size_t)b * NL + l) * 2 + d) * NH + h) * 4096 + (size_t)(16 * vb + fr) * 64 + 4 * fq;
#pragma unroll
            for (int T = 0; T < 4; ++T) S[T] = *(const f32x4*)(src + 16 * T); }
        else {
#pragma unroll
            for (int T = 0; T < 4; ++T) S[T] = (f32x4){0.f, 0.f, 0.f, 0.f}; }
        bf16x8 Apf[4][8]; u32x2 Npf[4][4];
#define CB_QI(step) ((((size_t)(cb + (d ? NC - 1 - (step) : (step)))) * 16 + h) * 2 + d)
#define CB_LOAD(u, step) do { const size_t q_ = CB_QI(step); const bf16* ps_ = PST + q_ * 4096 + fr * 64 + 8 * fq; const bf16* nc_ = NCT + q_ * 4096 + (16 * vb + fr) * 64 + 4 * fq; \
        _Pragma("unroll") for (int mt_ = 0; mt_ < 4; ++mt_) { Apf[u][2 * mt_] = *(const bf16x8*)(ps_ + mt_ * 1024); Apf[u][2 * mt_ + 1] = *(const bf16x8*)(ps_ + mt_ * 1024 + 32); Npf[u][mt_] = *(const u32x2*)(nc_ + 16 * mt_); } } while (0)
        CB_LOAD(0, 0); CB_LOAD(1, 1); CB_LOAD(2, 2); CB_LOAD(3, 3);
        for (int g = 0; g < NC; g += 4) {
#pragma unroll
            for (int u = 0; u < 4; ++u) {
                const int step = g + u; const size_t q = CB_QI(step);
                bf16* scg = SC + q * 4096 + (16 * vb + fr) * 64 + 4 * fq;
                asm volatile("" ::: "memory");
#pragma unroll
                for (int T = 0; T < 4; ++T) { const u32x2 w = pk4(S[T]); *(LAS u32x2*)(Sl + fr * LD16 + 16 * T + 4 * fq) = w; *(u32x2*)(scg + 16 * T) = w; }
                asm volatile("s_waitcnt lgkmcnt(0)" ::: "memory");
                const bf16x8 b0 = *(const LAS bf16x8*)(Sl + fr * LD16 + 8 * fq), b1 = *(const LAS bf16x8*)(Sl + fr * LD16 + 8 * fq + 32);
#pragma unroll
                for (int mt = 0; mt < 4; ++mt) { const u32x2 nw = Npf[u][mt];
                    f32x4 acc = (f32x4){__uint_as_float(nw.x << 16), __uint_as_float(nw.x & 0xffff0000u), __uint_as_float(nw.y << 16), __uint_as_float(nw.y & 0xffff0000u)};
                    acc = __builtin_amdgcn_mfma_f32_16x16x32_bf16(Apf[u][2 * mt], b0, acc, 0, 0, 0);
                    acc = __builtin_amdgcn_mfma_f32_16x16x32_bf16(Apf[u][2 * mt + 1], b1, acc, 0, 0, 0);
                    S[mt] = acc; }
                asm volatile("s_waitcnt lgkmcnt(0)" ::: "memory");
                if (step + 4 < NC) CB_LOAD(u, step + 4);
            }
        }
#undef CB_LOAD
#undef CB_QI
        if (!lat) { float* dst = F.out + (size_t)M * D + ((((size_t)b * NL + l) * 2 + d) * NH + h) * 4096 + (size_t)(16 * vb + fr) * 64 + 4 * fq;
#pragma unroll
            for (int T = 0; T < 4; ++T) *(f32x4*)(dst + 16 * T) = S[T]; }
    }
}

__device__ __forceinline__ void p_chunkC(Frame& F, int l) {
    PH_LOCALS(F); PH_LAYER(l);
    LAS unsigned char* lds = F.lds;
    const int fr = lane & 15, fq = lane >> 4, d = wave >> 2, nb = wave & 3;
    const bf16* PS = (const bf16*)(F.ws + WS_PS); const bf16* GATE = (const bf16*)(F.ws + WS_GATE); const float* BONUS = (const float*)(F.ws + WS_BONUS);
    bf16* O = (bf16*)(F.ws + WS_O);
    constexpr int NIT = (M / 64) * NH;
    bf16x8 fa[4][4], fb[4]; u32x4 pv, pg; float pb0, pb1;
#define CC_ISSUE(item_) do { const int ci_ = (item_) >> 4, h_ = (item_) & 15; const size_t qi_ = ((size_t)ci_ * 16 + h_) * 2 + d; \
        const bf16* sc_ = (const bf16*)(F.ws + WS_SC) + qi_ * 4096 + fr * 64 + 8 * fq; const bf16* vt_ = (const bf16*)(F.ws + WS_VTG) + qi_ * 4096 + fr * 64 + 8 * fq; \
        const bf16* py_ = (const bf16*)(F.ws + WS_PYT) + qi_ * 4096 + (16 * nb + fr) * 64 + 8 * fq; const bf16* qy_ = (const bf16*)(F.ws + WS_QYT) + qi_ * 4096 + (16 * nb + fr) * 64 + 8 * fq; \
        fb[0] = *(const bf16x8*)py_; fb[1] = *(const bf16x8*)(py_ + 32); fb[2] = *(const bf16x8*)qy_; fb[3] = *(const bf16x8*)(qy_ + 32); \
        _Pragma("unroll") for (int vt4_ = 0; vt4_ < 4; ++vt4_) { fa[vt4_][0] = *(const bf16x8*)(sc_ + vt4_ * 1024); fa[vt4_][1] = *(const bf16x8*)(sc_ + vt4_ * 1024 + 32); fa[vt4_][2] = *(const bf16x8*)(vt_ + vt4_ * 1024); fa[vt4_][3] = *(const bf16x8*)(vt_ + vt4_ * 1024 + 32); } \
        const int row_ = ci_ * 64 + (tid >> 3), chn_ = 64 * h_ + (tid & 7) * 8; \
        pv = *(const u32x4*)(PS + (size_t)row_ * CSH + 2 * DA + chn_); pg = *(const u32x4*)(GATE + (size_t)row_ * DA + chn_); pb0 = BONUS[(size_t)row_ * NH + h_]; pb1 = BONUS[((size_t)M + row_) * NH + h_]; } while (0)
    if (bx < NIT) CC_ISSUE(bx);
    for (int item = bx; item < NIT; item += G) {
        const int ci = item >> 4, h = item & 15, R0 = ci * 64;
        f32x4 acc[4]; float s = 0.f;
#pragma unroll
        for (int vtile = 0; vtile < 4; ++vtile) { f32x4 a = F4Z;
#pragma unroll
            for (int ks = 0; ks < 4; ++ks) a = __builtin_amdgcn_mfma_f32_16x16x32_bf16(fa[vtile][ks], fb[ks], a, 0, 0, 0);
            acc[vtile] = a; s += (a[0] + a[1]) + (a[2] + a[3]); }
        const u32x4 cv = pv, cgt = pg; const float bon = pb0 + pb1;
        if (item + G < NIT) CC_ISSUE(item + G);
        s += SHX(s, 16); s += SHX(s, 32);
        const float mean = s * (1.0f / 64.0f); float qv = 0.f;
#pragma unroll
        for (int vtile = 0; vtile < 4; ++vtile) { acc[vtile] = acc[vtile] - mean; const f32x4 a = acc[vtile]; qv += (a[0] * a[0] + a[1] * a[1]) + (a[2] * a[2] + a[3] * a[3]); }
        qv += SHX(qv, 16); qv += SHX(qv, 32);
        const float rstd = 1.0f / sqrtf(qv * (1.0f / 64.0f) + GN_EPS);
        const int tau = 16 * nb + fr, pos = d ? 63 - tau : tau;
        LAS float* Yd = (LAS float*)(lds + d * 17408);
#pragma unroll
        for (int vtile = 0; vtile < 4; ++vtile) { const int v0 = 16 * vtile + 4 * fq;
            const f32x4 gw = *(const f32x4*)(F.in[I_GNW] + (size_t)l * DA + 64 * h + v0), gb = *(const f32x4*)(F.in[I_GNB] + (size_t)l * DA + 64 * h + v0);
            *(LAS f32x4*)(Yd + pos * LD32 + v0) = acc[vtile] * rstd * gw + gb; }
        LBAR();
        { const int pos2 = tid >> 3, c8 = (tid & 7) * 8, row = R0 + pos2, chn = 64 * h + c8;
          const LAS float* Y0 = (const LAS float*)lds; const LAS float* Y1 = (const LAS float*)(lds + 17408);
          float v[8], gt[8], o[8]; unpack8(cv, v); unpack8(cgt, gt);
          const f32x4 y00 = *(const LAS f32x4*)(Y0 + pos2 * LD32 + c8), y01 = *(const LAS f32x4*)(Y0 + pos2 * LD32 + c8 + 4), y10 = *(const LAS f32x4*)(Y1 + pos2 * LD32 + c8), y11 = *(const LAS f32x4*)(Y1 + pos2 * LD32 + c8 + 4);
#pragma unroll
          for (int j = 0; j < 4; ++j) { o[j] = (y00[j] + y10[j] + bon * v[j]) * gt[j]; o[4 + j] = (y01[j] + y11[j] + bon * v[4 + j]) * gt[4 + j]; }
          *(u32x4*)(O + (size_t)row * D + chn) = pack8(o); }
        LBAR();
    }
#undef CC_ISSUE
}

__device__ __forceinline__ void p_final(Frame& F) {
    PH_LOCALS(F);
    const int gw = bx * NWAVES + wave, NGW = G * NWAVES;
    const float* fg = F.in[I_FNG];
    for (int row = gw; row < M; row += NGW) {
        float* xr = F.out + (size_t)row * D;
        f32x4 v[8]; float ss = 0.f;
#pragma unroll
        for (int j = 0; j < 8; ++j) { v[j] = *(const f32x4*)(xr + 4 * lane + 256 * j); ss += (v[j].x * v[j].x + v[j].y * v[j].y) + (v[j].z * v[j].z + v[j].w * v[j].w); }
        WAVE_SUM(ss); const float rstd = 1.0f / sqrtf(ss * (1.0f / D) + RMS_EPS);
#pragma unroll
        for (int j = 0; j < 8; ++j) { const int c = 4 * lane + 256 * j; *(f32x4*)(xr + c) = v[j] * rstd * *(const f32x4*)(fg + c); }
    }
}

constexpr int PH_PER_LAYER = 10, N_PHASES = 2 + NL * PH_PER_LAYER;
__global__ void __launch_bounds__(NWAVES * 64, 2) hymba_fwd(Args args) {
    extern __shared__ __attribute__((aligned(16))) unsigned char lds[];
    Frame F;
    F.lds = (LAS unsigned char*)lds;
    F.tid = threadIdx.x; F.lane = F.tid & 63; F.wave = __builtin_amdgcn_readfirstlane(F.tid >> 6);
    F.G = gridDim.x; F.bx = blockIdx.x;
    F.in = args.in; F.out = args.out; F.ws = args.ws;
    for (int u = F.tid; u < (LDS_BYTES - LDSCTL_OFF) / 4; u += NWAVES * 64) ((LAS unsigned*)(F.lds + LDSCTL_OFF))[u] = 0u;
    __syncthreads();
    volatile LAS unsigned* MISC = (volatile LAS unsigned*)(F.lds + MISC_OFF);
    unsigned* barw = (unsigned*)(F.ws + WS_CTL) + CW_BAR;
    XcdBarrier bar; bar.bar = barw; bar.x = 0; bar.st = nullptr;
    if (MK_N_LAUNCHES == 1) bar = xcd_barrier_post(barw, MISC + 8);
    const int lo = args.ph_lo, hi = args.ph_hi;
#define IN(k) (lo <= (k) && (k) < hi)
#define SEAM(k) do { if (MK_N_LAUNCHES == 1 && IN(k) && IN((k) + 1)) xcd_barrier(bar); } while (0)

    for (int rep = 0; rep < ((PROBE_DUP == 30) ? 2 : 1); ++rep)
    if (IN(0)) { p0_prologue(F); __syncthreads(); } SEAM(0);
    bf16* H = (bf16*)(F.ws + WS_H); bf16* O = (bf16*)(F.ws + WS_O); bf16* P = (bf16*)(F.ws + WS_P); bf16* HID = (bf16*)(F.ws + WS_HID);
    const float* mod = (const float*)(F.ws + WS_MOD);
    for (int l = 0; l < NL; ++l) {
        const int pb = 1 + l * PH_PER_LAYER;
        const float* xlo = l == 0 ? F.in[I_XP] : F.out; const float* xhi = l == 0 ? F.in[I_XS] : F.out + (size_t)MCTX * D;
        float* dummy = (float*)(F.ws + WS_P);
        for (int rep = 0; rep < ((PROBE_DUP == 7) ? 2 : 1); ++rep)
        if (IN(pb + 0)) { p_adaln(F, l, 0, xlo, xhi); } SEAM(pb + 0);
        for (int rep = 0; rep < ((PROBE_DUP == 1 || PROBE_DUP == 20) ? 2 : 1); ++rep)
        if (IN(pb + 1)) { pg8::Gemm g{H, (const bf16*)(F.ws + WS_WIN + l * SZ_WIN), M, PINP, D}; pg8::StaticOrder S; S.init(M, PINP, F.G, F.bx);
            EpiP E{P, PINP, CSH}; pg8::gemm_phase<EpiP, pg8::StaticOrder, true, true>(F.lds, g, S, E, F.wave); } SEAM(pb + 1);
        for (int rep = 0; rep < ((PROBE_DUP == 2) ? 2 : 1); ++rep)
        if (IN(pb + 2)) { p_shift(F, l); } SEAM(pb + 2);
        if (IN(pb + 3)) { for (int rep = 0; rep < ((PROBE_DUP == 3) ? 2 : 1); ++rep) p_chunkA(F, l); for (int rep = 0; rep < ((PROBE_DUP == 13) ? 2 : 1); ++rep) p_gmlp(F, l); } SEAM(pb + 3);
        for (int rep = 0; rep < ((PROBE_DUP == 4) ? 2 : 1); ++rep)
        if (IN(pb + 4)) { p_chunkB(F, l); } SEAM(pb + 4);
        for (int rep = 0; rep < ((PROBE_DUP == 5) ? 2 : 1); ++rep)
        if (IN(pb + 5)) { p_chunkC(F, l); } SEAM(pb + 5);
        if ((PROBE_DUP == 6 || PROBE_DUP == 20) && IN(pb + 6)) { pg8::Gemm g{O, (const bf16*)(F.ws + WS_WOUT + l * SZ_WOUT), M, D, D}; pg8::StaticOrder S; S.init(M, D, F.G, F.bx);
            EpiRes E{xlo, xhi, dummy, mod + (size_t)l * 5 * MODW, 2 * D}; pg8::gemm_phase<EpiRes, pg8::StaticOrder, true, true>(F.lds, g, S, E, F.wave); }
        if (IN(pb + 6)) { pg8::Gemm g{O, (const bf16*)(F.ws + WS_WOUT + l * SZ_WOUT), M, D, D}; pg8::StaticOrder S; S.init(M, D, F.G, F.bx);
            EpiRes E{xlo, xhi, F.out, mod + (size_t)l * 5 * MODW, 2 * D}; pg8::gemm_phase<EpiRes, pg8::StaticOrder, true, true>(F.lds, g, S, E, F.wave); } SEAM(pb + 6);
        for (int rep = 0; rep < ((PROBE_DUP == 7) ? 2 : 1); ++rep)
        if (IN(pb + 7)) { p_adaln(F, l, 1, F.out, F.out + (size_t)MCTX * D); } SEAM(pb + 7);
        for (int rep = 0; rep < ((PROBE_DUP == 8 || PROBE_DUP == 20) ? 2 : 1); ++rep)
        if (IN(pb + 8)) { pg8::Gemm g{H, (const bf16*)(F.ws + WS_WGU + l * SZ_WGU), M, NGU, D}; pg8::StaticOrder S; S.init(M, NGU, F.G, F.bx);
            EpiSwi E{HID, DFF}; pg8::gemm_phase<EpiSwi, pg8::StaticOrder, true, true>(F.lds, g, S, E, F.wave); } SEAM(pb + 8);
        if ((PROBE_DUP == 9 || PROBE_DUP == 20) && IN(pb + 9)) { pg8::Gemm g{HID, (const bf16*)(F.ws + WS_WD + l * SZ_WD), M, D, DFF}; pg8::StaticOrder S; S.init(M, D, F.G, F.bx);
            EpiRes E{F.out, F.out + (size_t)MCTX * D, dummy, mod + (size_t)l * 5 * MODW, 5 * D}; pg8::gemm_phase<EpiRes, pg8::StaticOrder, true, true>(F.lds, g, S, E, F.wave); }
        if (IN(pb + 9)) { pg8::Gemm g{HID, (const bf16*)(F.ws + WS_WD + l * SZ_WD), M, D, DFF}; pg8::StaticOrder S; S.init(M, D, F.G, F.bx);
            EpiRes E{F.out, F.out + (size_t)MCTX * D, F.out, mod + (size_t)l * 5 * MODW, 5 * D}; pg8::gemm_phase<EpiRes, pg8::StaticOrder, true, true>(F.lds, g, S, E, F.wave); } SEAM(pb + 9);
    }
    if (IN(N_PHASES - 1)) { p_final(F); }
#undef IN
#undef SEAM
}

extern "C" void kernel_launch(void* const* d_in, const int* in_sizes, int n_in, void* d_out, int out_size, void* d_ws, size_t ws_size, hipStream_t stream) {
    static int grid = 0;
    if (grid == 0) {
        if (n_in != 30 || ws_size < WS_END) { fprintf(stderr, "kernel_launch: need 30 inputs and >= %zu bytes of workspace; got n_in %d, ws %zu\n", (size_t)WS_END, n_in, ws_size); grid = -1; return; }
        int dev = 0, cus = 0, per_cu = 0;
        if (hipGetDevice(&dev) != hipSuccess || hipDeviceGetAttribute(&cus, hipDeviceAttributeMultiprocessorCount, dev) != hipSuccess) { grid = -1; return; }
        if (hipFuncSetAttribute((const void*)hymba_fwd, hipFuncAttributeMaxDynamicSharedMemorySize, LDS_BYTES) != hipSuccess) { fprintf(stderr, "kernel_launch: hipFuncSetAttribute failed\n"); grid = -1; return; }
        if (hipOccupancyMaxActiveBlocksPerMultiprocessor(&per_cu, (const void*)hymba_fwd, NWAVES * 64, LDS_BYTES) != hipSuccess || per_cu < 1)
            fprintf(stderr, "kernel_launch: note: occupancy query reports %d workgroups per CU\n", per_cu);
        (void)hipGetLastError();
        grid = cus;
    }
    if (grid < 0) return;
    if (hipMemsetAsync((char*)d_ws + WS_CTL, 0, CTL_ZERO_BYTES, stream) != hipSuccess) return;
    Args a{};
    for (int i = 0; i < 30; ++i) a.in[i] = (const float*)d_in[i];
    a.out = (float*)d_out; a.ws = (unsigned char*)d_ws; a.pad = 0;
    if (MK_N_LAUNCHES == 1) {
        a.ph_lo = 0; a.ph_hi = N_PHASES; a.li = 0;
        hipLaunchKernelGGL(hymba_fwd, dim3(grid), dim3(NWAVES * 64), LDS_BYTES, stream, a);
    } else {
        for (int k = 0; k < N_PHASES; ++k) { a.ph_lo = k; a.ph_hi = k + 1; a.li = k;
            hipLaunchKernelGGL(hymba_fwd, dim3(grid), dim3(NWAVES * 64), LDS_BYTES, stream, a); }
    }
}
```

Before: 11.97 ms.

## Split GEMM tail tiles into half-width units, relayout LoRA buffer, move gMLP phase

Several changes land at once. The residual GEMMs (w_out and FFN down) now run full rounds with a static order, and the leftover tail tiles are split into two half-N units so more workgroups share the last wave. The LoRA columns of the shifted projection are written to a new fragment-ordered workspace buffer, so chunkA can load them with contiguous per-lane reads. The gMLP work moves from phase 3 to phase 4, running on workgroups above index 64 alongside chunkB, and chunkC gains a macro-based software-prefetch restructure. Scheduler indices are also forced into scalar registers. These changes add complexity and risk load imbalance or correctness issues on the tail path.

After: 10.95 ms. 8.5% less time.

```diff
diff --git a/kernel.hip b/kernel.hip
--- a/kernel.hip
+++ b/kernel.hip
@@ -24,29 +24,44 @@
 __host__ __device__ __forceinline__ void stage_rc(int b, int& R, int& C) { const int st = b / 1024, sb = b % 1024, swz = sb ^ (((sb >> 9) & 1) << 5); R = (st >> 1) * 16 + swz / 64; C = (st & 1) * 32 + (swz % 64) / 2; }
 __host__ __device__ __forceinline__ int perm32(int rho) { const int n = rho >> 4, i = rho & 15; return 8 * (i >> 2) + 4 * n + (i & 3); }
 
-struct Unit { int pm, pn; };
+struct Unit { int pm, pn, k0, nk, bh; };
 struct Gemm { const bf16_t* A; const bf16_t* Bt; int M, N, K; };
 
 struct StaticOrder {
-    int nM, nN, nwg, G, c;
-    __host__ __device__ void init(int M, int N, int G_, int c_) { nM = M / BM; nN = N / BM; nwg = nM * nN; G = G_; c = c_; }
+    int nM, nN, nwg, G, c, nkt, full, rem;
+    __host__ __device__ void init(int M, int N, int G_, int c_, int K_) { nM = M / BM; nN = N / BM; nwg = nM * nN; G = G_; c = c_; nkt = K_ / BK; full = nwg / G; rem = nwg - full * G; }
     __host__ __device__ bool next(int i, Unit& u) const {
         const long L = (long)i * G + c; if (L >= nwg) return false;
         int wgid = (int)L; { const int q = nwg / NXCD, r = nwg % NXCD, xcd = wgid % NXCD, off = wgid / NXCD; wgid = (xcd < r ? xcd * (q + 1) : r * (q + 1) + (xcd - r) * q) + off; }
         const int nig = WGM * nN, gid = wgid / nig, fm = gid * WGM, gsz = (nM - fm) < WGM ? (nM - fm) : WGM;
-        u.pm = fm + ((wgid % nig) % gsz); u.pn = (wgid % nig) / gsz; return true;
+        u.pm = fm + ((wgid % nig) % gsz); u.pn = (wgid % nig) / gsz; u.k0 = 0; u.nk = nkt; u.bh = -1;
+#if defined(__HIP_DEVICE_COMPILE__)
+        u.pm = __builtin_amdgcn_readfirstlane(u.pm); u.pn = __builtin_amdgcn_readfirstlane(u.pn);
+#endif
+        return true;
     }
     __device__ __forceinline__ void a_ready(const Unit&) const {}
     __device__ __forceinline__ void done(const Unit&) const {}
 };
+struct FullRoundsOrder : StaticOrder {
+    __host__ __device__ bool split() const { return rem > 0 && 2 * rem <= G; }
+    __host__ __device__ bool next(int i, Unit& u) const { if (split() && i >= full) return false; return StaticOrder::next(i, u); }
+};
+struct TailHalfOrder : StaticOrder {
+    __host__ __device__ bool next(int i, Unit& u) const {
+        if (!(rem > 0 && 2 * rem <= G) || i > 0 || c >= 2 * rem) return false;
+        StaticOrder t = *this; t.c = c >> 1; if (!t.StaticOrder::next(full, u)) return false;
+        u.bh = c & 1; return true;
+    }
+};
 
 __device__ __forceinline__ unsigned cvt_pk_bf16(float lo, float hi) { unsigned r; asm volatile("v_cvt_pk_bf16_f32 %0, %1, %2" : "=v"(r) : "v"(lo), "v"(hi)); return r; }
 
-template <class Epi, class Sched, bool ALIGN_EPI = false, bool SP2 = false>
+template <class Epi, class Sched, bool ALIGN_EPI = false, bool SP2 = false, bool HALFB = false>
 __device__ __forceinline__ void gemm_phase(PG8_LAS unsigned char* lds, const Gemm g, const Sched& S, const Epi& E, int wid) {
     asm volatile("" : "+s"(wid)); int lane; asm volatile("v_mbcnt_lo_u32_b32 %0, -1, 0\n\tv_mbcnt_hi_u32_b32 %0, -1, %0" : "=v"(lane));
     const int tid = wid * 64 + lane, wr = wid >> 2, wc = wid & 3, fr = lane & 15, fq = lane >> 4;
-    const int K = g.K, nt = K / BK;
+    const int K = g.K;
     unsigned voffA[2], voffB[2];
 #pragma unroll
     for (int i = 0; i < 2; ++i) { int R, C; stage_rc(tid * 16 + i * 8192, R, C); const int Rb = Epi::PERM ? ((R & ~31) + perm32(R & 31)) : R;
@@ -54,6 +69,7 @@
     const size_t kstep = (size_t)(BK * 2);
     const size_t hstep = (size_t)HALF * K * 2;
     const size_t tstep = 2 * hstep;
+    const size_t bhs = HALFB ? 0 : hstep;
     const unsigned ldsw = (unsigned)wid * 1024u;
     const int aoff = lds_byte(wr * 64 + fr, fq * 8), boff = lds_byte(wc * 32 + fr, fq * 8);
 #define PG8_SA(b, h) (((b) * 2 + (h)) * HTB)
@@ -80,24 +96,25 @@
 #pragma unroll
                 for (int n = 0; n < 2; ++n) acc[a][b][m][n] = (f32x4){0.f, 0.f, 0.f, 0.f};
     bf16x8 At[4][2], B0[2][2], B1[2][2];
-    const char* cA = (const char*)g.A + (size_t)cur.pm * tstep; const char* cB = (const char*)g.Bt + (size_t)cur.pn * tstep;
+    const char* cA = (const char*)g.A + (size_t)cur.pm * tstep + (size_t)cur.k0 * kstep; const char* cB = (const char*)g.Bt + (size_t)cur.pn * tstep + (size_t)cur.k0 * kstep + (HALFB ? (size_t)cur.bh * hstep : 0);
     S.a_ready(cur);
     if constexpr (SP2) {
-        PG8_STAGE(PG8_SB(0, 0), cB, voffB); PG8_STAGE(PG8_SB(0, 1), cB + hstep, voffB); PG8_STAGE(PG8_SA(0, 0), cA, voffA); PG8_STAGE(PG8_SA(0, 1), cA + hstep, voffA);
+        PG8_STAGE(PG8_SB(0, 0), cB, voffB); PG8_STAGE(PG8_SB(0, 1), cB + bhs, voffB); PG8_STAGE(PG8_SA(0, 0), cA, voffA); PG8_STAGE(PG8_SA(0, 1), cA + hstep, voffA);
         if (wr == 1) PG8_BAR;
         PG8_WAIT_V(2); PG8_BAR;
-        PG8_STAGE(PG8_SB(1, 0), cB + kstep, voffB); PG8_STAGE(PG8_SA(1, 0), cA + kstep, voffA); PG8_STAGE(PG8_SB(1, 1), cB + hstep + kstep, voffB);
+        PG8_STAGE(PG8_SB(1, 0), cB + kstep, voffB); PG8_STAGE(PG8_SA(1, 0), cA + kstep, voffA); PG8_STAGE(PG8_SB(1, 1), cB + bhs + kstep, voffB);
         PG8_WAIT_V(6); PG8_BAR;
     } else {
-        PG8_STAGE(PG8_SB(0, 0), cB, voffB); PG8_STAGE(PG8_SA(0, 0), cA, voffA); PG8_STAGE(PG8_SB(0, 1), cB + hstep, voffB); PG8_STAGE(PG8_SA(0, 1), cA + hstep, voffA);
+        PG8_STAGE(PG8_SB(0, 0), cB, voffB); PG8_STAGE(PG8_SA(0, 0), cA, voffA); PG8_STAGE(PG8_SB(0, 1), cB + bhs, voffB); PG8_STAGE(PG8_SA(0, 1), cA + hstep, voffA);
         if (wr == 1) PG8_BAR;
         PG8_WAIT_V(4); PG8_BAR;
-        PG8_STAGE(PG8_SB(1, 0), cB + kstep, voffB); PG8_STAGE(PG8_SA(1, 0), cA + kstep, voffA); PG8_STAGE(PG8_SB(1, 1), cB + hstep + kstep, voffB);
+        PG8_STAGE(PG8_SB(1, 0), cB + kstep, voffB); PG8_STAGE(PG8_SA(1, 0), cA + kstep, voffA); PG8_STAGE(PG8_SB(1, 1), cB + bhs + kstep, voffB);
         PG8_WAIT_V(6); PG8_BAR;
     }
     for (;;) {
         const bool has_next = S.next(ui + 1, nxt);
-        const char* nA = has_next ? (const char*)g.A + (size_t)nxt.pm * tstep : cA; const char* nB = has_next ? (const char*)g.Bt + (size_t)nxt.pn * tstep : cB;
+        const char* nA = has_next ? (const char*)g.A + (size_t)nxt.pm * tstep + (size_t)nxt.k0 * kstep : cA; const char* nB = has_next ? (const char*)g.Bt + (size_t)nxt.pn * tstep + (size_t)nxt.k0 * kstep + (HALFB ? (size_t)nxt.bh * hstep : 0) : cB;
+        const int nt = cur.nk;
         for (int t = 0; t < nt; t += 2) {
             const bool last = (t == nt - 2);
             const char* a1 = cA + (size_t)(t + 1) * kstep;
@@ -105,14 +122,14 @@
             const char* a3 = a2 + kstep; const char* b3 = b2 + kstep;
             if (last && has_next) S.a_ready(nxt);
             if constexpr (SP2) {
-            PG8_LDB(B0, 0, 0); PG8_LDB(B1, 0, 1); PG8_SCHED; PG8_LDA(At, 0, 0); PG8_STAGE(PG8_SA(1, 1), a1 + hstep, voffA);
-            PG8_WAIT_V(8); PG8_WAIT_L(0); PG8_BAR; PG8_MMA(0, 0, At, B0); PG8_MMA(0, 1, At, B1); PG8_BAR; PG8_SCHED;
-            PG8_LDA(At, 0, 1); PG8_STAGE(PG8_SB(0, 0), b2, voffB); PG8_STAGE(PG8_SB(0, 1), b2 + hstep, voffB); PG8_STAGE(PG8_SA(0, 0), a2, voffA);
-            PG8_WAIT_V(8); PG8_WAIT_L(0); PG8_BAR; PG8_MMA(1, 0, At, B0); PG8_MMA(1, 1, At, B1); PG8_BAR; PG8_SCHED;
-            PG8_LDB(B0, 1, 0); PG8_LDB(B1, 1, 1); PG8_SCHED; PG8_LDA(At, 1, 0); PG8_STAGE(PG8_SA(0, 1), a2 + hstep, voffA);
-            PG8_WAIT_V(8); PG8_WAIT_L(0); PG8_BAR; PG8_MMA(0, 0, At, B0); PG8_MMA(0, 1, At, B1); PG8_BAR; PG8_SCHED;
-            PG8_LDA(At, 1, 1); PG8_STAGE(PG8_SB(1, 0), b3, voffB); PG8_STAGE(PG8_SB(1, 1), b3 + hstep, voffB); PG8_STAGE(PG8_SA(1, 0), a3, voffA);
-            PG8_WAIT_V(8); PG8_WAIT_L(0); PG8_BAR; PG8_MMA(1, 0, At, B0); PG8_MMA(1, 1, At, B1); PG8_BAR; PG8_SCHED;
+            PG8_LDB(B0, 0, 0); if constexpr (!HALFB) PG8_LDB(B1, 0, 1); PG8_SCHED; PG8_LDA(At, 0, 0); PG8_STAGE(PG8_SA(1, 1), a1 + hstep, voffA);
+            PG8_WAIT_V(8); PG8_WAIT_L(0); PG8_BAR; PG8_MMA(0, 0, At, B0); if constexpr (!HALFB) PG8_MMA(0, 1, At, B1); PG8_BAR; PG8_SCHED;
+            PG8_LDA(At, 0, 1); PG8_STAGE(PG8_SB(0, 0), b2, voffB); PG8_STAGE(PG8_SB(0, 1), b2 + bhs, voffB); PG8_STAGE(PG8_SA(0, 0), a2, voffA);
+            PG8_WAIT_V(8); PG8_WAIT_L(0); PG8_BAR; PG8_MMA(1, 0, At, B0); if constexpr (!HALFB) PG8_MMA(1, 1, At, B1); PG8_BAR; PG8_SCHED;
+            PG8_LDB(B0, 1, 0); if constexpr (!HALFB) PG8_LDB(B1, 1, 1); PG8_SCHED; PG8_LDA(At, 1, 0); PG8_STAGE(PG8_SA(0, 1), a2 + hstep, voffA);
+            PG8_WAIT_V(8); PG8_WAIT_L(0); PG8_BAR; PG8_MMA(0, 0, At, B0); if constexpr (!HALFB) PG8_MMA(0, 1, At, B1); PG8_BAR; PG8_SCHED;
+            PG8_LDA(At, 1, 1); PG8_STAGE(PG8_SB(1, 0), b3, voffB); PG8_STAGE(PG8_SB(1, 1), b3 + bhs, voffB); PG8_STAGE(PG8_SA(1, 0), a3, voffA);
+            PG8_WAIT_V(8); PG8_WAIT_L(0); PG8_BAR; PG8_MMA(1, 0, At, B0); if constexpr (!HALFB) PG8_MMA(1, 1, At, B1); PG8_BAR; PG8_SCHED;
             } else {
             PG8_LDB(B0, 0, 0); PG8_SCHED; PG8_LDA(At, 0, 0); PG8_STAGE(PG8_SA(1, 1), a1 + hstep, voffA);
             PG8_WAIT_L(8); PG8_BAR; PG8_WAIT_L(0); PG8_MMA(0, 0, At, B0); PG8_BAR; PG8_SCHED;
@@ -120,7 +137,7 @@
             PG8_BAR; PG8_WAIT_L(0); PG8_MMA(0, 1, At, B1); PG8_BAR;
             PG8_LDA(At, 0, 1); PG8_STAGE(PG8_SA(0, 0), a2, voffA);
             PG8_BAR; PG8_WAIT_L(0); PG8_MMA(1, 0, At, B0); PG8_BAR; PG8_SCHED;
-            PG8_STAGE(PG8_SB(0, 1), b2 + hstep, voffB);
+            PG8_STAGE(PG8_SB(0, 1), b2 + bhs, voffB);
             PG8_WAIT_V(6); PG8_BAR; PG8_MMA(1, 1, At, B1); PG8_BAR;
             PG8_LDB(B0, 1, 0); PG8_SCHED; PG8_LDA(At, 1, 0); PG8_STAGE(PG8_SA(0, 1), a2 + hstep, voffA);
             PG8_WAIT_L(8); PG8_BAR; PG8_WAIT_L(0); PG8_MMA(0, 0, At, B0); PG8_BAR; PG8_SCHED;
@@ -128,7 +145,7 @@
             PG8_BAR; PG8_WAIT_L(0); PG8_MMA(0, 1, At, B1); PG8_BAR;
             PG8_LDA(At, 1, 1); PG8_STAGE(PG8_SA(1, 0), a3, voffA);
             PG8_BAR; PG8_WAIT_L(0); PG8_MMA(1, 0, At, B0); PG8_BAR; PG8_SCHED;
-            PG8_STAGE(PG8_SB(1, 1), b3 + hstep, voffB);
+            PG8_STAGE(PG8_SB(1, 1), b3 + bhs, voffB);
             PG8_WAIT_V(6); PG8_BAR; PG8_MMA(1, 1, At, B1); PG8_BAR;
             }
         }
@@ -199,10 +216,13 @@
 constexpr size_t WS_QYT = WS_PYT + SZ_CH;
 constexpr size_t WS_VTG = WS_QYT + SZ_CH;
 constexpr size_t WS_SC = WS_VTG + SZ_CH;
-constexpr size_t WS_END1 = WS_SC + SZ_CH;
+constexpr size_t WS_LORA = WS_SC + SZ_CH;
+constexpr size_t WS_END1 = WS_LORA + (size_t)M * 288 * 2;
 constexpr size_t WS_HID = WS_GATE;
 constexpr size_t WS_END = WS_END1 > WS_HID + (size_t)M * DFF * 2 ? WS_END1 : WS_HID + (size_t)M * DFF * 2;
 constexpr int CW_BAR = 4096;
+constexpr int CW_SPLIT = 16384;
+static_assert((CW_SPLIT + NL * 640 * 64) * 4 <= (int)CTL_ZERO_BYTES, "control words inside the memset region");
 
 constexpr int RING_BYTES = 131072;
 constexpr int LDSCTL_OFF = 15 * 9216, MISC_OFF = LDSCTL_OFF + 320;
@@ -343,21 +363,22 @@
         const float* gv = modl + (size_t)midx * MODW + goff;
         const float* base = pm < 16 ? xlo + (size_t)pm * 256 * D : xhi + (size_t)(pm - 16) * 256 * D;
         float* ob = xout + (size_t)pm * 256 * D;
-        const int col0 = u.pn * 256 + wc * 32 + 4 * fq;
+        const bool half = u.bh >= 0;
+        const int col0 = u.pn * 256 + (u.bh > 0 ? 128 : 0) + wc * 32 + 4 * fq;
         f32x4 gvv[2][2];
 #pragma unroll
         for (int bj = 0; bj < 2; ++bj)
 #pragma unroll
-            for (int n = 0; n < 2; ++n) gvv[bj][n] = *(const f32x4*)(gv + col0 + bj * 128 + n * 16);
+            for (int n = 0; n < 2; ++n) gvv[bj][n] = (bj == 1 && half) ? (f32x4){0.f, 0.f, 0.f, 0.f} : *(const f32x4*)(gv + col0 + bj * 128 + n * 16);
 #pragma unroll
         for (int ai = 0; ai < 2; ++ai)
 #pragma unroll
             for (int m = 0; m < 4; ++m) { const size_t off = (size_t)(ai * 128 + wr * 64 + m * 16 + fr) * D + col0;
 #pragma unroll
-                for (int bj = 0; bj < 2; ++bj)
-#pragma unroll
-                    for (int n = 0; n < 2; ++n) { const f32x4 xo = *(const f32x4*)(base + off + bj * 128 + n * 16);
-                        *(f32x4*)(ob + off + bj * 128 + n * 16) = xo + gvv[bj][n] * acc[ai][bj][m][n]; }
+                for (int bj = 0; bj < 2; ++bj) { if (bj == 1 && half) continue;
+#pragma unroll
+                    for (int n = 0; n < 2; ++n) { const size_t o = off + bj * 128 + n * 16;
+                        *(f32x4*)(ob + o) = *(const f32x4*)(base + o) + gvv[bj][n] * acc[ai][bj][m][n]; } }
                 if (m & 1) asm volatile("" ::: "memory"); }
     }
 };
@@ -496,7 +517,7 @@
 }
 __device__ __forceinline__ void p_shift(Frame& F, int l) {
     PH_LOCALS(F); PH_LAYER(l);
-    const bf16* P = (const bf16*)(F.ws + WS_P); bf16* PS = (bf16*)(F.ws + WS_PS);
+    const bf16* P = (const bf16*)(F.ws + WS_P); bf16* PS = (bf16*)(F.ws + WS_PS); bf16* LORA = (bf16*)(F.ws + WS_LORA);
     const float* mu = F.in[I_MU] + (size_t)l * 4 * CSH;
     constexpr int CG = CSH / 8;
     const int rpw = (M + G - 1) / G, rbeg = bx * rpw, rend = (rbeg + rpw < M) ? rbeg + rpw : M;
@@ -528,7 +549,9 @@
                 else if (act == 2) {
 #pragma unroll
                     for (int jx = 0; jx < 8; ++jx) a[jx] = fsigmoid(a[jx]); }
-                *(u32x4*)(PS + (size_t)row * CSH + col) = pack8(a); } }
+                if (col >= 3 * DA) { const int cgl = (col - 3 * DA) >> 3;
+                    *(u32x4*)(LORA + ((((size_t)(row >> 4) * 9 + (cgl >> 2)) * 64 + 16 * (cgl & 3) + (row & 15)) << 3)) = pack8(a); }
+                else *(u32x4*)(PS + (size_t)row * CSH + col) = pack8(a); } }
         }
     }
 }
@@ -544,8 +567,8 @@
     const s16x4g hi = __builtin_amdgcn_ds_read_tr16_b64_v4i16((LAS s16x4g*)(p + 4 * ld));
     return (bf16x8){lo[0], lo[1], lo[2], lo[3], hi[0], hi[1], hi[2], hi[3]};
 }
-__device__ __forceinline__ void p_gmlp(Frame& F, int l) {
-    PH_LOCALS(F); PH_LAYER(l);
+__device__ __forceinline__ void p_gmlp(Frame& F, int l, int slot, int nslots) {
+    PH_LOCALS(F); PH_LAYER(l); (void)bx; (void)G;
     const bf16* P = (const bf16*)(F.ws + WS_P); bf16* O = (bf16*)(F.ws + WS_O);
     const bf16* wsp = (const bf16*)(F.ws + WS_WSP) + (size_t)l * 8 * 128 * 128;
     LAS bf16* VN = (LAS bf16*)F.lds;
@@ -556,8 +579,10 @@
     u32x4 pvv[4];
 #define GM_ISSUE(item_) do { const bf16* src_ = P + (size_t)(((item_) >> 3) * 128 + jrow) * PINP + CSH + DB + 128 * ((item_) & 7) + 32 * q4; \
         _Pragma("unroll") for (int i_ = 0; i_ < 4; ++i_) pvv[i_] = *(const u32x4*)(src_ + 8 * i_); } while (0)
-    if (bx < NIT) GM_ISSUE(bx);
-    for (int item = bx; item < NIT; item += G) {
+    if (slot < 0) return;
+    LBAR();
+    if (slot < NIT) GM_ISSUE(slot);
+    for (int item = slot; item < NIT; item += nslots) {
         const int cb = item >> 3, g = item & 7, R0 = cb * 128;
         u32x4 pu[4]; { const bf16* up = P + (size_t)(R0 + jrow) * PINP + CSH + 128 * g + 32 * q4;
 #pragma unroll
@@ -586,7 +611,7 @@
 #pragma unroll
               for (int jj = 0; jj < 4; ++jj) { o[jj] = v[8 * i + jj] * rstd * g0[jj] + b0[jj]; o[4 + jj] = v[8 * i + 4 + jj] * rstd * g1[jj] + b1[jj]; }
               *(LAS u32x4*)(VN + jrow * VTS + 32 * q4 + 8 * i) = pack8(o); } }
-        if (item + G < NIT) GM_ISSUE(item + G);
+        if (item + nslots < NIT) GM_ISSUE(item + nslots);
         LBAR();
 #pragma unroll
         for (int mt = 0; mt < 8; ++mt) { f32x4 acc = F4Z;
@@ -621,6 +646,7 @@
     for (int r = 0; r < 4; ++r) dst[(m0 + 4 * fq + r) * LD16 + n0 + fr] = (bf16)f2bf(a[r]); }
 __device__ __forceinline__ f32x4 ld4bf(const LAS bf16* p) { const u32x2 w = *(const LAS u32x2*)p; return (f32x4){__uint_as_float(w.x << 16), __uint_as_float(w.x & 0xffff0000u), __uint_as_float(w.y << 16), __uint_as_float(w.y & 0xffff0000u)}; }
 
+__device__ __forceinline__ int fm_off(int n0, int m0, int fr, int fq) { return ((((n0 >> 4) * 2 + (m0 >> 5)) * 64 + (2 * ((m0 >> 4) & 1) + (fq >> 1)) * 16 + fr) << 3) + 4 * (fq & 1); }
 typedef short s16x4 __attribute__((ext_vector_type(4)));
 __device__ __forceinline__ bf16x8 frag_tr(const LAS bf16* X, int kbase, int c0, int fr, int fq) {
     const LAS bf16* p = X + (kbase + 8 * fq + (fr >> 2)) * LD16 + c0 + 4 * (fr & 3);
@@ -648,9 +674,9 @@
     LAS float* BT = (LAS float*)(lds + 14 * T16B + 256);
     u32x4 pf_w[2], pf_a[2], pf_g[5], pf_r, pf_k, pf_v; bf16x8 Bg[2][5], Bw[2][2], Ba[2][2]; float biw[2], bia[2];
 #define CA_ISSUE(item_, d_) do { const int ci_ = (item_) >> 4, h_ = (item_) & 15, R0_ = ci_ * 64; int lane0 = lane00; asm volatile("" : "+v"(lane0)); \
-        const bf16* arow_ = PS + (size_t)(R0_ + 16 * (wave >> 1) + (lane0 & 15)) * CSH + 3 * DA + 8 * (lane0 >> 4); \
-        pf_w[0] = *(const u32x4*)arow_; pf_w[1] = *(const u32x4*)(arow_ + 32); pf_a[0] = *(const u32x4*)(arow_ + 64); pf_a[1] = *(const u32x4*)(arow_ + 96); \
-        if ((d_) == 0) { _Pragma("unroll") for (int ks_ = 0; ks_ < 5; ++ks_) { pf_g[ks_] = *(const u32x4*)(arow_ + 128 + 32 * ks_); \
+        const bf16* arow_ = (const bf16*)(F.ws + WS_LORA) + ((((size_t)(R0_ >> 4) + (wave >> 1)) * 9 * 64 + lane0) << 3); \
+        pf_w[0] = *(const u32x4*)arow_; pf_w[1] = *(const u32x4*)(arow_ + 512); pf_a[0] = *(const u32x4*)(arow_ + 1024); pf_a[1] = *(const u32x4*)(arow_ + 1536); \
+        if ((d_) == 0) { _Pragma("unroll") for (int ks_ = 0; ks_ < 5; ++ks_) { pf_g[ks_] = *(const u32x4*)(arow_ + 2048 + 512 * ks_); \
             _Pragma("unroll") for (int nn_ = 0; nn_ < 2; ++nn_) Bg[nn_][ks_] = *(const bf16x8*)(g2t + (size_t)(64 * h_ + 16 * ((wave & 1) * 2 + nn_) + (lane0 & 15)) * 160 + 8 * (lane0 >> 4) + 32 * ks_); } } \
         _Pragma("unroll") for (int nn_ = 0; nn_ < 2; ++nn_) { const int n_ = 64 * h_ + 16 * ((wave & 1) * 2 + nn_) + (lane0 & 15); \
             biw[nn_] = F.in[I_W0][((size_t)l * 2 + (d_)) * DA + n_]; bia[nn_] = F.in[I_A0][((size_t)l * 2 + (d_)) * DA + n_]; \
@@ -662,9 +688,10 @@
     LAS float* HC = (LAS float*)(lds + 14 * T16B + 1280);
     for (int item = bx; item < (M / 64) * NH; item += G) {
         const int ci = item >> 4, h = item & 15, R0 = ci * 64;
-        if (h != hcur) { hcur = h;
+        { (void)hcur;
             LBAR();
             { const int t_ = wave * 64 + lane0; if (t_ < 192) { const int w_ = t_ >> 6, c_ = t_ & 63; HC[t_] = (w_ == 0 ? F.in[I_KK] : (w_ == 1 ? F.in[I_KA] : F.in[I_RK]))[(size_t)l * DA + 64 * h + c_]; } } }
+#pragma unroll
         for (int d = 0; d < 2; ++d) {
             const size_t qi = ((size_t)ci * 16 + h) * 2 + d;
             const bf16x8 cBw[2][2] = {{Bw[0][0], Bw[0][1]}, {Bw[1][0], Bw[1][1]}}, cBa[2][2] = {{Ba[0][0], Ba[0][1]}, {Ba[1][0], Ba[1][1]}}; const float cbw[2] = {biw[0], biw[1]}, cba[2] = {bia[0], bia[1]};
@@ -680,14 +707,15 @@
                   const float biasw = cbw[nn], biasa = cba[nn]; (void)n;
                   float lw[4], c[4];
 #pragma unroll
-                  for (int r = 0; r < 4; ++r) lw[r] = -0.6065306597126334f * fsigmoid(biasw + accw[r]);
+                  for (int r = 0; r < 4; ++r) lw[r] = -0.8750345269f * fsigmoid(biasw + accw[r]);
                   if (d == 0) { c[0] = lw[0]; c[1] = c[0] + lw[1]; c[2] = c[1] + lw[2]; c[3] = c[2] + lw[3]; }
                   else { c[3] = lw[3]; c[2] = c[3] + lw[2]; c[1] = c[2] + lw[1]; c[0] = c[1] + lw[0]; }
                   const float tot = d == 0 ? c[3] : c[0];
                   const float t1 = SHX(tot, 16), t2 = SHX(tot, 32), t3 = SHX(tot, 48);
-                  float off = 0.f;
-                  { const int q1 = fq ^ 1, q2 = fq ^ 2, q3 = fq ^ 3;
-                    off += (d ? q1 > fq : q1 < fq) ? t1 : 0.f; off += (d ? q2 > fq : q2 < fq) ? t2 : 0.f; off += (d ? q3 > fq : q3 < fq) ? t3 : 0.f; }
+                  float off;
+                  { const int sg = d ? -1 : 1, q1 = fq ^ 1, q2 = fq ^ 2, q3 = fq ^ 3;
+                    const int k1 = (sg * (q1 - fq)) >> 31, k2 = (sg * (q2 - fq)) >> 31, k3 = (sg * (q3 - fq)) >> 31;
+                    off = (__int_as_float(__float_as_int(t1) & k1) + __int_as_float(__float_as_int(t2) & k2)) + __int_as_float(__float_as_int(t3) & k3); }
 #pragma unroll
                   for (int r = 0; r < 4; ++r) { const int pos = m0 + 4 * fq + r, tau = d ? 63 - pos : pos;
                       LW[tau * LD32 + nl] = c[r] + off; AL[tau * LD32 + nl] = fsigmoid(biasa + acca[r]); }
@@ -701,49 +729,66 @@
 #pragma unroll
                       for (int ks = 0; ks < 5; ++ks) acc = __builtin_amdgcn_mfma_f32_16x16x32_bf16(ag[ks], Bg[nn][ks], acc, 0, 0, 0);
 #pragma unroll
-                      for (int r = 0; r < 4; ++r) GATE[(size_t)(R0 + m0 + 4 * fq + r) * DA + n] = (bf16)f2bf(acc[r]); } } }
+                      for (int r = 0; r < 4; ++r) SLOT(11)[(m0 + 4 * fq + r) * LD16 + 16 * (np + nn) + fr] = (bf16)f2bf(acc[r]); (void)n; } } }
             LBAR();
             { STG; const LAS float* AL = SLOTF(5); const LAS float* LW = SLOTF(7);
-              const int tau = tid >> 3, c8 = (tid & 7) * 8, pos = d ? 63 - tau : tau, row = R0 + pos, chn = 64 * h + c8, blk = tau >> 4;
-              float r[8], k[8], v[8];
-              unpack8(cr, r); unpack8(ck, k); const u32x4 vraw = cv; unpack8(vraw, v);
-              float offb[8], totC[8];
-#pragma unroll
-              for (int j = 0; j < 8; ++j) { offb[j] = 0.f; totC[j] = 0.f; }
+              const int tau = tid >> 3, c8 = (tid & 7) * 8, pos = d ? 63 - tau : tau, row = R0 + pos, blk = wave >> 1;
+              f32x2 r[4], k[4];
+              { const u32x4 q = cr; r[0] = (f32x2){__uint_as_float(q.x << 16), __uint_as_float(q.x & 0xffff0000u)}; r[1] = (f32x2){__uint_as_float(q.y << 16), __uint_as_float(q.y & 0xffff0000u)};
+                r[2] = (f32x2){__uint_as_float(q.z << 16), __uint_as_float(q.z & 0xffff0000u)}; r[3] = (f32x2){__uint_as_float(q.w << 16), __uint_as_float(q.w & 0xffff0000u)}; }
+              { const u32x4 q = ck; k[0] = (f32x2){__uint_as_float(q.x << 16), __uint_as_float(q.x & 0xffff0000u)}; k[1] = (f32x2){__uint_as_float(q.y << 16), __uint_as_float(q.y & 0xffff0000u)};
+                k[2] = (f32x2){__uint_as_float(q.z << 16), __uint_as_float(q.z & 0xffff0000u)}; k[3] = (f32x2){__uint_as_float(q.w << 16), __uint_as_float(q.w & 0xffff0000u)}; }
+              f32x2 offb[4], totC[4];
+#pragma unroll
+              for (int j = 0; j < 4; ++j) { offb[j] = (f32x2){0.f, 0.f}; totC[j] = (f32x2){0.f, 0.f}; }
 #pragma unroll
               for (int b = 0; b < 4; ++b) { const f32x4 x0 = *(const LAS f32x4*)(BT + b * 64 + c8), x1 = *(const LAS f32x4*)(BT + b * 64 + c8 + 4);
-#pragma unroll
-                  for (int j = 0; j < 4; ++j) { totC[j] += x0[j]; totC[4 + j] += x1[j]; if (b < blk) { offb[j] += x0[j]; offb[4 + j] += x1[j]; } } }
-              float kk[8], ss = 0.f, ckk[8], cka[8], crk[8];
-#pragma unroll
-              for (int j = 0; j < 8; ++j) { ckk[j] = HC[c8 + j]; cka[j] = HC[64 + c8 + j]; crk[j] = HC[128 + c8 + j]; }
-#pragma unroll
-              for (int j = 0; j < 8; ++j) { kk[j] = k[j] * ckk[j]; ss += kk[j] * kk[j]; }
+                  const f32x2 y[4] = {{x0[0], x0[1]}, {x0[2], x0[3]}, {x1[0], x1[1]}, {x1[2], x1[3]}};
+                  const float fb = b < blk ? 1.0f : 0.0f;
+#pragma unroll
+                  for (int j = 0; j < 4; ++j) { totC[j] += y[j]; offb[j] += y[j] * fb; } }
+              f32x2 ckk[4], cka[4], crk[4];
+              { const f32x4 a0 = *(const LAS f32x4*)(HC + c8), a1 = *(const LAS f32x4*)(HC + c8 + 4), b0 = *(const LAS f32x4*)(HC + 64 + c8), b1 = *(const LAS f32x4*)(HC + 64 + c8 + 4), c0 = *(const LAS f32x4*)(HC + 128 + c8), c1 = *(const LAS f32x4*)(HC + 128 + c8 + 4);
+                ckk[0] = (f32x2){a0[0], a0[1]}; ckk[1] = (f32x2){a0[2], a0[3]}; ckk[2] = (f32x2){a1[0], a1[1]}; ckk[3] = (f32x2){a1[2], a1[3]};
+                cka[0] = (f32x2){b0[0], b0[1]}; cka[1] = (f32x2){b0[2], b0[3]}; cka[2] = (f32x2){b1[0], b1[1]}; cka[3] = (f32x2){b1[2], b1[3]};
+                crk[0] = (f32x2){c0[0], c0[1]}; crk[1] = (f32x2){c0[2], c0[3]}; crk[2] = (f32x2){c1[0], c1[1]}; crk[3] = (f32x2){c1[2], c1[3]}; }
+              f32x2 kk[4], s2 = (f32x2){0.f, 0.f};
+#pragma unroll
+              for (int j = 0; j < 4; ++j) { kk[j] = k[j] * ckk[j]; s2 += kk[j] * kk[j]; }
+              float ss = s2.x + s2.y;
               ss += SHX(ss, 1); ss += SHX(ss, 2); ss += SHX(ss, 4);
               const float rn = 1.0f / sqrtf(fmaxf(ss, 1e-24f));
-              float alv[8], csv[8], csm[8];
+              f32x2 alv[4], csv[4], csm[4];
               { const f32x4 a0 = *(const LAS f32x4*)(AL + tau * LD32 + c8), a1 = *(const LAS f32x4*)(AL + tau * LD32 + c8 + 4), c0 = *(const LAS f32x4*)(LW + tau * LD32 + c8), c1 = *(const LAS f32x4*)(LW + tau * LD32 + c8 + 4);
-                const int tm = (tau & 15) ? tau - 1 : tau; const f32x4 e0 = *(const LAS f32x4*)(LW + tm * LD32 + c8), e1 = *(const LAS f32x4*)(LW + tm * LD32 + c8 + 4);
-#pragma unroll
-                for (int j = 0; j < 4; ++j) { alv[j] = a0[j]; alv[4 + j] = a1[j]; csv[j] = c0[j] + offb[j]; csv[4 + j] = c1[j] + offb[4 + j];
-                    csm[j] = (tau & 15) ? e0[j] + offb[j] : offb[j]; csm[4 + j] = (tau & 15) ? e1[j] + offb[4 + j] : offb[4 + j]; } }
-              float at[8], rt[8], bt[8], kt[8], bh[8], kh[8], bon = 0.f;
-#pragma unroll
-              for (int j = 0; j < 8; ++j) { const float al = alv[j], cs = csv[j], csC = totC[j];
-                  const float kkn = kk[j] * rn, kd = k[j] * (1.0f + (al - 1.0f) * cka[j]), bb = kkn * al;
-                  bon += r[j] * kd * crk[j];
-                  const float encs = __expf(-cs), eh = __expf(csC - cs);
-                  at[j] = -__expf(csm[j]) * kkn; rt[j] = __expf(cs) * r[j]; bt[j] = encs * bb; kt[j] = encs * kd; bh[j] = eh * bb; kh[j] = eh * kd;
-                  if (tau == 63) gC[c8 + j] = __expf(csC); }
-              *(LAS u32x4*)(SLOT(0) + tau * LD16 + c8) = pack8(at); *(LAS u32x4*)(SLOT(1) + tau * LD16 + c8) = pack8(rt);
-              *(LAS u32x4*)(SLOT(2) + tau * LD16 + c8) = pack8(bt); *(LAS u32x4*)(SLOT(3) + tau * LD16 + c8) = pack8(kt);
-              *(LAS u32x4*)(SLOT(4) + tau * LD16 + c8) = pack8(bh); *(LAS u32x4*)(SLOT(9) + tau * LD16 + c8) = pack8(kh);
-              *(LAS u32x4*)(SLOT(10) + tau * LD16 + c8) = vraw;
+                const int tm = (tau & 15) ? tau - 1 : tau; f32x4 e0 = *(const LAS f32x4*)(LW + tm * LD32 + c8), e1 = *(const LAS f32x4*)(LW + tm * LD32 + c8 + 4);
+                if ((tau & 15) == 0) { e0 = F4Z; e1 = F4Z; }
+                alv[0] = (f32x2){a0[0], a0[1]}; alv[1] = (f32x2){a0[2], a0[3]}; alv[2] = (f32x2){a1[0], a1[1]}; alv[3] = (f32x2){a1[2], a1[3]};
+                csv[0] = (f32x2){c0[0], c0[1]} + offb[0]; csv[1] = (f32x2){c0[2], c0[3]} + offb[1]; csv[2] = (f32x2){c1[0], c1[1]} + offb[2]; csv[3] = (f32x2){c1[2], c1[3]} + offb[3];
+                csm[0] = (f32x2){e0[0], e0[1]} + offb[0]; csm[1] = (f32x2){e0[2], e0[3]} + offb[1]; csm[2] = (f32x2){e1[0], e1[1]} + offb[2]; csm[3] = (f32x2){e1[2], e1[3]} + offb[3]; }
+              f32x2 at[4], rt[4], bt[4], kt[4], bh[4], kh[4], bon2 = (f32x2){0.f, 0.f};
+#pragma unroll
+              for (int j = 0; j < 4; ++j) { const f32x2 al = alv[j], cs = csv[j], dh = totC[j] - cs;
+                  const f32x2 kkn = kk[j] * rn, kd = k[j] * ((al - 1.0f) * cka[j] + 1.0f), bb = kkn * al;
+                  bon2 += r[j] * kd * crk[j];
+                  const f32x2 encs = (f32x2){__builtin_amdgcn_exp2f(-cs.x), __builtin_amdgcn_exp2f(-cs.y)}, eh = (f32x2){__builtin_amdgcn_exp2f(dh.x), __builtin_amdgcn_exp2f(dh.y)};
+                  const f32x2 ecm = (f32x2){__builtin_amdgcn_exp2f(csm[j].x), __builtin_amdgcn_exp2f(csm[j].y)}, ecs = (f32x2){__builtin_amdgcn_exp2f(cs.x), __builtin_amdgcn_exp2f(cs.y)};
+                  at[j] = -(ecm * kkn); rt[j] = ecs * r[j]; bt[j] = encs * bb; kt[j] = encs * kd; bh[j] = eh * bb; kh[j] = eh * kd; }
+              if (tau == 63) {
+#pragma unroll
+                  for (int j = 0; j < 4; ++j) { gC[c8 + 2 * j] = __builtin_amdgcn_exp2f(totC[j].x); gC[c8 + 2 * j + 1] = __builtin_amdgcn_exp2f(totC[j].y); } }
+#define PK8V(a) ((u32x4){pk2(a[0].x, a[0].y), pk2(a[1].x, a[1].y), pk2(a[2].x, a[2].y), pk2(a[3].x, a[3].y)})
+              *(LAS u32x4*)(SLOT(0) + tau * LD16 + c8) = PK8V(at); *(LAS u32x4*)(SLOT(1) + tau * LD16 + c8) = PK8V(rt);
+              *(LAS u32x4*)(SLOT(2) + tau * LD16 + c8) = PK8V(bt); *(LAS u32x4*)(SLOT(3) + tau * LD16 + c8) = PK8V(kt);
+              *(LAS u32x4*)(SLOT(4) + tau * LD16 + c8) = PK8V(bh); *(LAS u32x4*)(SLOT(9) + tau * LD16 + c8) = PK8V(kh);
+#undef PK8V
+              *(LAS u32x4*)(SLOT(10) + tau * LD16 + c8) = cv;
+              if (d == 0) *(u32x4*)(GATE + (size_t)row * DA + 64 * h + c8) = *(const LAS u32x4*)(SLOT(11) + pos * LD16 + c8);
+              float bon = bon2.x + bon2.y;
               bon += SHX(bon, 1); bon += SHX(bon, 2); bon += SHX(bon, 4);
-              if ((tid & 7) == 0) BONUS[((size_t)d * M + row) * NH + h] = bon; }
+              BONUS[((size_t)d * M + row) * NH + h] = bon; }
             LBAR();
             }
-            { const int nitem = d == 0 ? item : item + G, nd = d ^ 1; if (nitem < (M / 64) * NH) CA_ISSUE(nitem, nd); }
+            { int nitem = d == 0 ? item : item + G; const int nd = d ^ 1; if (nitem >= (M / 64) * NH) nitem = item; CA_ISSUE(nitem, nd); }
             for (int repB = 0; repB < (PROBE_SUB == 2 ? 2 : 1); ++repB) {
             { STG; bf16x8 aB[2], aA[2], aK[2];
 #pragma unroll
@@ -760,34 +805,36 @@
                   st_nat(SLOT(5), n0, m0, fr, fq, p0); st_nat(SLOT(6), n0, m0, fr, fq, p1); st_nat(SLOT(7), n0, m0, fr, fq, t0);
                   st_nat(SLOT(8), n0, m0, fr, fq, p2); st_nat(SLOT(11), n0, m0, fr, fq, p3); st_nat(SLOT(12), n0, m0, fr, fq, p4); } }
             LBAR();
-            { STG; bf16x8 aR[2], aT[2];
-#pragma unroll
-              for (int ks = 0; ks < 2; ++ks) { aR[ks] = frag_rm(SLOT(6), m0, ks, fr, fq); aT[ks] = frag_rm(SLOT(5), m0, ks, fr, fq); }
-#pragma unroll
-              for (int nn = 0; nn < 2; ++nn) { const int n0 = 16 * (np + nn); bf16x8 bT[2], bR[2];
-#pragma unroll
-                  for (int ks = 0; ks < 2; ++ks) { bT[ks] = frag_rm(SLOT(5), n0, ks, fr, fq); bR[ks] = frag_rm(SLOT(6), n0, ks, fr, fq); }
-                  st_nat(SLOT(3), n0, m0, fr, fq, mm2(aR, bT, F4Z)); st_nat(SLOT(2), n0, m0, fr, fq, mm2(aT, bR, F4Z)); } }
+#define MM1(a, b, c) __builtin_amdgcn_mfma_f32_16x16x32_bf16(a, b, c, 0, 0, 0)
+            { STG; const int b = wave >> 2, bm0 = 32 * b + 16 * ((wave >> 1) & 1), bn0 = 32 * b + 16 * (wave & 1), oc = 32 * (1 - b) - 32 * b;
+              const bf16x8 aT = frag_rm(SLOT(5), bm0, b, fr, fq), aR = frag_rm(SLOT(6), bm0, b, fr, fq), bR = frag_rm(SLOT(6), bn0, b, fr, fq), bT = frag_rm(SLOT(5), bn0, b, fr, fq);
+              st_nat(SLOT(2), bn0, bm0, fr, fq, MM1(aT, bR, F4Z)); st_nat(SLOT(2), bn0, bm0 + oc, fr, fq, MM1(aR, bT, F4Z)); }
             LBAR();
 #pragma unroll
-            for (int kq = 1; kq <= 5; ++kq) {
-                STG; const int pin_rm = (kq & 1) ? 2 : 6, pin_t = (kq & 1) ? 3 : 5, pout_rm = (kq & 1) ? 6 : 2, pout_t = (kq & 1) ? 5 : 3, tin = (kq & 1) ? 7 : 13, tout = (kq & 1) ? 13 : 7;
-                bf16x8 aPT[2], aPR[2];
-#pragma unroll
-                for (int ks = 0; ks < 2; ++ks) { aPT[ks] = frag_rm(SLOT(pin_t), m0, ks, fr, fq); aPR[ks] = frag_rm(SLOT(pin_rm), m0, ks, fr, fq); }
-#pragma unroll
-                for (int nn = 0; nn < 2; ++nn) { const int n0 = 16 * (np + nn); bf16x8 bT[2], bPT[2], bPR[2];
-#pragma unroll
-                    for (int ks = 0; ks < 2; ++ks) { bT[ks] = frag_rm(SLOT(tin), n0, ks, fr, fq); bPT[ks] = frag_rm(SLOT(pin_t), n0, ks, fr, fq); bPR[ks] = frag_rm(SLOT(pin_rm), n0, ks, fr, fq); }
-                    st_nat(SLOT(tout), n0, m0, fr, fq, mm2(aPT, bT, ld4bf(SLOT(tin) + (n0 + fr) * LD16 + m0 + 4 * fq)));
-                    if (kq < 5) { st_nat(SLOT(pout_t), n0, m0, fr, fq, mm2(aPR, bPT, F4Z)); st_nat(SLOT(pout_rm), n0, m0, fr, fq, mm2(aPT, bPR, F4Z)); } }
+            for (int kq = 1; kq <= 4; ++kq) {
+                STG; const int b = wave >> 2, bm0 = 32 * b + 16 * ((wave >> 1) & 1), bn0 = 32 * b + 16 * (wave & 1), oc = 32 * (1 - b) - 32 * b;
+                const int pin = (kq & 1) ? 2 : 3, pout = (kq & 1) ? 3 : 2, tin = (kq & 1) ? 7 : 13, tout = (kq & 1) ? 13 : 7;
+                const bf16x8 aPT = frag_rm(SLOT(pin), bm0, 1 - b, fr, fq), bTn = frag_rm(SLOT(tin), bn0, b, fr, fq);
+                st_nat(SLOT(tout), bn0, bm0, fr, fq, MM1(aPT, bTn, ld4bf(SLOT(tin) + (bn0 + fr) * LD16 + bm0 + 4 * fq)));
+                if (kq < 4) { const bf16x8 aPR = frag_rm(SLOT(pin), bm0, b, fr, fq), bPR = frag_rm(SLOT(pin), bn0, b, fr, fq), bPT = frag_rm(SLOT(pin), bn0, 1 - b, fr, fq);
+                    st_nat(SLOT(pout), bn0, bm0, fr, fq, MM1(aPT, bPR, F4Z));
+                    st_nat(SLOT(pout), bn0, bm0 + oc, fr, fq, MM1(aPR, bPT, F4Z)); }
                 LBAR();
             }
+            { STG; if (wave < 4) { const int xm0 = 16 * ((wave >> 1) & 1), xn0 = 32 + 16 * (wave & 1);
+                  const bf16x8 a = frag_rm(SLOT(6), xm0, 1, fr, fq), bb = frag_tr(SLOT(7), 32, xn0, fr, fq);
+                  st_nat(SLOT(13), xn0, xm0, fr, fq, MM1(a, bb, F4Z)); } }
+            LBAR();
+            { STG; if (wave < 4) { const int tn0 = 32 + 16 * ((wave >> 1) & 1), tm0 = 16 * (wave & 1);
+                  const bf16x8 a = frag_rm(SLOT(13), tn0, 0, fr, fq), bb = frag_rm(SLOT(7), tm0, 0, fr, fq);
+                  st_nat(SLOT(7), tm0, tn0, fr, fq, MM1(a, bb, F4Z)); } }
+            LBAR();
+#undef MM1
             { STG; const int xt = wave, n0 = 16 * (xt & 3); bf16x8 b[2];
               if (xt < 4) { b[0] = frag_rm(SLOT(11), n0, 0, fr, fq); b[1] = frag_rm(SLOT(11), n0, 1, fr, fq); }
               else { b[0] = frag_tr(SLOT(4), 0, n0, fr, fq); b[1] = frag_tr(SLOT(4), 32, n0, fr, fq); }
 #pragma unroll
-              for (int mm = 0; mm < 4; ++mm) { bf16x8 a[2] = {frag_rm(SLOT(13), 16 * mm, 0, fr, fq), frag_rm(SLOT(13), 16 * mm, 1, fr, fq)};
+              for (int mm = 0; mm < 4; ++mm) { bf16x8 a[2] = {frag_rm(SLOT(7), 16 * mm, 0, fr, fq), frag_rm(SLOT(7), 16 * mm, 1, fr, fq)};
                   st_nat(xt < 4 ? SLOT(5) : SLOT(6), n0, 16 * mm, fr, fq, mm2(a, b, F4Z)); } }
             LBAR();
             }
@@ -802,15 +849,15 @@
 #pragma unroll
                   for (int r = 0; r < 4; ++r) { psi[r] = (mb + r == n) ? gC[n] : 0.f; qsi[r] = bf2f(SLOT(9)[(mb + r) * LD16 + n]); }
                   const f32x4 ps = mm2(aAt, bBh, psi), qs = mm2(aAk, bBh, qsi);
-                  *(u32x2*)(pyt + n * 64 + mb) = pk4(py); *(u32x2*)(qyt + n * 64 + mb) = pk4(qy); *(u32x2*)(pst + n * 64 + mb) = pk4(ps);
+                  { const int fo = fm_off(n0, m0, fr, fq); *(u32x2*)(pyt + fo) = pk4(py); *(u32x2*)(qyt + fo) = pk4(qy); *(u32x2*)(pst + fo) = pk4(ps); }
                   st_nat(SLOT(2), n0, m0, fr, fq, qs); } }
             LBAR();
             { STG; bf16* nct = (bf16*)(F.ws + WS_NCT) + qi * 4096; bf16* vtg = (bf16*)(F.ws + WS_VTG) + qi * 4096;
               bf16x8 a[2] = {frag_rm(SLOT(2), m0, 0, fr, fq), frag_rm(SLOT(2), m0, 1, fr, fq)};
 #pragma unroll
               for (int nn = 0; nn < 2; ++nn) { const int n0 = 16 * (np + nn); bf16x8 b[2] = {frag_tr(SLOT(10), 0, n0, fr, fq), frag_tr(SLOT(10), 32, n0, fr, fq)};
-                  *(u32x2*)(nct + (n0 + fr) * 64 + m0 + 4 * fq) = pk4(mm2(a, b, F4Z));
-                  if (mt == 0) { *(bf16x8*)(vtg + (n0 + fr) * 64 + 8 * fq) = b[0]; *(bf16x8*)(vtg + (n0 + fr) * 64 + 32 + 8 * fq) = b[1]; } } }
+                  *(u32x2*)(nct + ((((n0 >> 4) * 4 + mt) * 64 + lane) << 2)) = pk4(mm2(a, b, F4Z));
+                  if (nn == (mt >> 1)) { const bf16x8 bs = (mt & 1) ? b[1] : b[0]; *(bf16x8*)(vtg + ((((n0 >> 4) * 2 + (mt & 1)) * 64 + lane) << 3)) = bs; } } }
             LBAR();
             }
         }
@@ -824,47 +871,81 @@
     const int fr = lane & 15, fq = lane >> 4;
     LAS bf16* Sl = (LAS bf16*)(F.lds + wave * 2304);
     const bf16* PST = (const bf16*)(F.ws + WS_PST); const bf16* NCT = (const bf16*)(F.ws + WS_NCT); bf16* SC = (bf16*)(F.ws + WS_SC);
-    for (int t = bx + G * wave; t < 2560; t += G * NWAVES) {
-        const bool lat = t < 512; const int tt = lat ? t : t - 512; const int chain = tt >> 2, vb = tt & 3;
-        const int b = chain >> 5, h = (chain >> 1) & 15, d = chain & 1;
-        const int cb = lat ? 64 + b * 64 : b * 4, NC = lat ? 64 : 4;
+    for (int cp = bx; cp < 64; cp += G) {
+        const int cslot = wave >> 2, chain = 2 * cp + cslot, vb = wave & 3, b = chain >> 5, h = (chain >> 1) & 15, d = chain & 1, cb = 64 + b * 64; constexpr int NC = 64;
+        LAS bf16* AL = (LAS bf16*)(F.lds + 20480) + cslot * 3 * 4096;
         f32x4 S[4];
-        if (lat) { const float* src = F.in[I_STATE] + ((((size_t)b * NL + l) * 2 + d) * NH + h) * 4096 + (size_t)(16 * vb + fr) * 64 + 4 * fq;
-#pragma unroll
-            for (int T = 0; T < 4; ++T) S[T] = *(const f32x4*)(src + 16 * T); }
-        else {
-#pragma unroll
-            for (int T = 0; T < 4; ++T) S[T] = (f32x4){0.f, 0.f, 0.f, 0.f}; }
+        { const float* src = F.in[I_STATE] + ((((size_t)b * NL + l) * 2 + d) * NH + h) * 4096 + (size_t)(16 * vb + fr) * 64 + 4 * fq;
+#pragma unroll
+          for (int T = 0; T < 4; ++T) S[T] = *(const f32x4*)(src + 16 * T); }
+        bf16x8 Aq[8][2]; u32x2 Nq[8][4];
+#define LB_QI(step) ((((size_t)(cb + (d ? NC - 1 - (step) : (step)))) * 16 + h) * 2 + d)
+#define LB_LDA(u, step) do { const int st_ = (step) < NC ? (step) : NC - 1; const bf16* ps_ = PST + LB_QI(st_) * 4096 + vb * 1024 + lane * 8; Aq[u][0] = *(const bf16x8*)ps_; Aq[u][1] = *(const bf16x8*)(ps_ + 512); } while (0)
+#define LB_LDN(u, step) do { const int st_ = (step) < NC ? (step) : NC - 1; const bf16* nc_ = NCT + LB_QI(st_) * 4096 + ((vb * 4 * 64 + lane) << 2); \
+        _Pragma("unroll") for (int mt_ = 0; mt_ < 4; ++mt_) Nq[u][mt_] = *(const u32x2*)(nc_ + mt_ * 256); } while (0)
+#pragma unroll
+        for (int u = 0; u < 8; ++u) { LB_LDA(u, u); LB_LDN(u, u); }
+        *(LAS bf16x8*)(AL + ((vb * 2 + 0) * 64 + lane) * 8) = Aq[0][0]; *(LAS bf16x8*)(AL + ((vb * 2 + 1) * 64 + lane) * 8) = Aq[0][1];
+        LB_LDA(0, 8);
+        for (int g = 0; g < NC; g += 8) {
+#pragma unroll
+            for (int u = 0; u < 8; ++u) {
+                const int step = g + u; const size_t q = LB_QI(step); bf16* scg = SC + q * 4096;
+#pragma unroll
+                for (int T = 0; T < 4; ++T) { const u32x2 w = pk4(S[T]); *(LAS u32x2*)(Sl + fr * LD16 + 16 * T + 4 * fq) = w; *(u32x2*)(scg + fm_off(16 * vb, 16 * T, fr, fq)) = w; }
+                { LAS bf16* nb_ = AL + ((step + 1) % 3) * 4096; const int u1 = (u + 1) & 7;
+                  *(LAS bf16x8*)(nb_ + ((vb * 2 + 0) * 64 + lane) * 8) = Aq[u1][0]; *(LAS bf16x8*)(nb_ + ((vb * 2 + 1) * 64 + lane) * 8) = Aq[u1][1];
+                  LB_LDA(u1, step + 9); }
+                LBAR();
+                const LAS bf16* cbuf = AL + (step % 3) * 4096 + lane * 8;
+                const bf16x8 b0 = *(const LAS bf16x8*)(Sl + fr * LD16 + 8 * fq), b1 = *(const LAS bf16x8*)(Sl + fr * LD16 + 8 * fq + 32);
+#pragma unroll
+                for (int mt = 0; mt < 4; ++mt) { const u32x2 nw = Nq[u][mt];
+                    f32x4 acc = (f32x4){__uint_as_float(nw.x << 16), __uint_as_float(nw.x & 0xffff0000u), __uint_as_float(nw.y << 16), __uint_as_float(nw.y & 0xffff0000u)};
+                    acc = __builtin_amdgcn_mfma_f32_16x16x32_bf16(*(const LAS bf16x8*)(cbuf + (mt * 2) * 512), b0, acc, 0, 0, 0);
+                    acc = __builtin_amdgcn_mfma_f32_16x16x32_bf16(*(const LAS bf16x8*)(cbuf + (mt * 2 + 1) * 512), b1, acc, 0, 0, 0);
+                    S[mt] = acc; }
+                LB_LDN(u, step + 8);
+            }
+        }
+#undef LB_LDA
+#undef LB_LDN
+#undef LB_QI
+        LBAR();
+    }
+    const int w0 = (G > 64) ? (bx - 64) * NWAVES + wave : bx * NWAVES + wave, wst = (G > 64) ? (G - 64) * NWAVES : G * NWAVES;
+    if (G > 64 && bx < 64) return;
+    for (int t = w0; t < 2048; t += wst) {
+        const int chain = t >> 2, vb = t & 3, b = chain >> 5, h = (chain >> 1) & 15, d = chain & 1, cb = b * 4; constexpr int NC = 4;
+        f32x4 S[4];
+#pragma unroll
+        for (int T = 0; T < 4; ++T) S[T] = (f32x4){0.f, 0.f, 0.f, 0.f};
         bf16x8 Apf[4][8]; u32x2 Npf[4][4];
 #define CB_QI(step) ((((size_t)(cb + (d ? NC - 1 - (step) : (step)))) * 16 + h) * 2 + d)
-#define CB_LOAD(u, step) do { const size_t q_ = CB_QI(step); const bf16* ps_ = PST + q_ * 4096 + fr * 64 + 8 * fq; const bf16* nc_ = NCT + q_ * 4096 + (16 * vb + fr) * 64 + 4 * fq; \
-        _Pragma("unroll") for (int mt_ = 0; mt_ < 4; ++mt_) { Apf[u][2 * mt_] = *(const bf16x8*)(ps_ + mt_ * 1024); Apf[u][2 * mt_ + 1] = *(const bf16x8*)(ps_ + mt_ * 1024 + 32); Npf[u][mt_] = *(const u32x2*)(nc_ + 16 * mt_); } } while (0)
+#define CB_LOAD(u, step) do { const size_t q_ = CB_QI(step); const bf16* ps_ = PST + q_ * 4096 + lane * 8; const bf16* nc_ = NCT + q_ * 4096 + ((vb * 4 * 64 + lane) << 2); \
+        _Pragma("unroll") for (int mt_ = 0; mt_ < 4; ++mt_) { Apf[u][2 * mt_] = *(const bf16x8*)(ps_ + mt_ * 1024); Apf[u][2 * mt_ + 1] = *(const bf16x8*)(ps_ + mt_ * 1024 + 512); Npf[u][mt_] = *(const u32x2*)(nc_ + mt_ * 256); } } while (0)
         CB_LOAD(0, 0); CB_LOAD(1, 1); CB_LOAD(2, 2); CB_LOAD(3, 3);
-        for (int g = 0; g < NC; g += 4) {
-#pragma unroll
-            for (int u = 0; u < 4; ++u) {
-                const int step = g + u; const size_t q = CB_QI(step);
-                bf16* scg = SC + q * 4096 + (16 * vb + fr) * 64 + 4 * fq;
-                asm volatile("" ::: "memory");
-#pragma unroll
-                for (int T = 0; T < 4; ++T) { const u32x2 w = pk4(S[T]); *(LAS u32x2*)(Sl + fr * LD16 + 16 * T + 4 * fq) = w; *(u32x2*)(scg + 16 * T) = w; }
-                asm volatile("s_waitcnt lgkmcnt(0)" ::: "memory");
-                const bf16x8 b0 = *(const LAS bf16x8*)(Sl + fr * LD16 + 8 * fq), b1 = *(const LAS bf16x8*)(Sl + fr * LD16 + 8 * fq + 32);
-#pragma unroll
-                for (int mt = 0; mt < 4; ++mt) { const u32x2 nw = Npf[u][mt];
-                    f32x4 acc = (f32x4){__uint_as_float(nw.x << 16), __uint_as_float(nw.x & 0xffff0000u), __uint_as_float(nw.y << 16), __uint_as_float(nw.y & 0xffff0000u)};
-                    acc = __builtin_amdgcn_mfma_f32_16x16x32_bf16(Apf[u][2 * mt], b0, acc, 0, 0, 0);
-                    acc = __builtin_amdgcn_mfma_f32_16x16x32_bf16(Apf[u][2 * mt + 1], b1, acc, 0, 0, 0);
-                    S[mt] = acc; }
-                asm volatile("s_waitcnt lgkmcnt(0)" ::: "memory");
-                if (step + 4 < NC) CB_LOAD(u, step + 4);
-            }
+#pragma unroll
+        for (int u = 0; u < 4; ++u) {
+            const int step = u; const size_t q = CB_QI(step); bf16* scg = SC + q * 4096;
+            asm volatile("" ::: "memory");
+#pragma unroll
+            for (int T = 0; T < 4; ++T) { const u32x2 w = pk4(S[T]); *(LAS u32x2*)(Sl + fr * LD16 + 16 * T + 4 * fq) = w; *(u32x2*)(scg + fm_off(16 * vb, 16 * T, fr, fq)) = w; }
+            asm volatile("s_waitcnt lgkmcnt(0)" ::: "memory");
+            const bf16x8 b0 = *(const LAS bf16x8*)(Sl + fr * LD16 + 8 * fq), b1 = *(const LAS bf16x8*)(Sl + fr * LD16 + 8 * fq + 32);
+#pragma unroll
+            for (int mt = 0; mt < 4; ++mt) { const u32x2 nw = Npf[u][mt];
+                f32x4 acc = (f32x4){__uint_as_float(nw.x << 16), __uint_as_float(nw.x & 0xffff0000u), __uint_as_float(nw.y << 16), __uint_as_float(nw.y & 0xffff0000u)};
+                acc = __builtin_amdgcn_mfma_f32_16x16x32_bf16(Apf[u][2 * mt], b0, acc, 0, 0, 0);
+                acc = __builtin_amdgcn_mfma_f32_16x16x32_bf16(Apf[u][2 * mt + 1], b1, acc, 0, 0, 0);
+                S[mt] = acc; }
+            asm volatile("s_waitcnt lgkmcnt(0)" ::: "memory");
         }
 #undef CB_LOAD
 #undef CB_QI
-        if (!lat) { float* dst = F.out + (size_t)M * D + ((((size_t)b * NL + l) * 2 + d) * NH + h) * 4096 + (size_t)(16 * vb + fr) * 64 + 4 * fq;
-#pragma unroll
-            for (int T = 0; T < 4; ++T) *(f32x4*)(dst + 16 * T) = S[T]; }
+        { float* dst = F.out + (size_t)M * D + ((((size_t)b * NL + l) * 2 + d) * NH + h) * 4096 + (size_t)(16 * vb + fr) * 64 + 4 * fq;
+#pragma unroll
+          for (int T = 0; T < 4; ++T) *(f32x4*)(dst + 16 * T) = S[T]; }
     }
 }
 
@@ -875,47 +956,45 @@
     const bf16* PS = (const bf16*)(F.ws + WS_PS); const bf16* GATE = (const bf16*)(F.ws + WS_GATE); const float* BONUS = (const float*)(F.ws + WS_BONUS);
     bf16* O = (bf16*)(F.ws + WS_O);
     constexpr int NIT = (M / 64) * NH;
-    bf16x8 fa[4][4], fb[4]; u32x4 pv, pg; float pb0, pb1;
-#define CC_ISSUE(item_) do { const int ci_ = (item_) >> 4, h_ = (item_) & 15; const size_t qi_ = ((size_t)ci_ * 16 + h_) * 2 + d; \
-        const bf16* sc_ = (const bf16*)(F.ws + WS_SC) + qi_ * 4096 + fr * 64 + 8 * fq; const bf16* vt_ = (const bf16*)(F.ws + WS_VTG) + qi_ * 4096 + fr * 64 + 8 * fq; \
-        const bf16* py_ = (const bf16*)(F.ws + WS_PYT) + qi_ * 4096 + (16 * nb + fr) * 64 + 8 * fq; const bf16* qy_ = (const bf16*)(F.ws + WS_QYT) + qi_ * 4096 + (16 * nb + fr) * 64 + 8 * fq; \
-        fb[0] = *(const bf16x8*)py_; fb[1] = *(const bf16x8*)(py_ + 32); fb[2] = *(const bf16x8*)qy_; fb[3] = *(const bf16x8*)(qy_ + 32); \
-        _Pragma("unroll") for (int vt4_ = 0; vt4_ < 4; ++vt4_) { fa[vt4_][0] = *(const bf16x8*)(sc_ + vt4_ * 1024); fa[vt4_][1] = *(const bf16x8*)(sc_ + vt4_ * 1024 + 32); fa[vt4_][2] = *(const bf16x8*)(vt_ + vt4_ * 1024); fa[vt4_][3] = *(const bf16x8*)(vt_ + vt4_ * 1024 + 32); } \
+    f32x4 gnw[4], gnb[4]; int hcur = -1;
+    bf16x8 fa0[4][4], fb0[4]; u32x4 pv0, pg0; float pb00, pb01;
+#define CC_ISSUE(item_, fa, fb, pv, pg, pb0, pb1) do { const int ci_ = (item_) >> 4, h_ = (item_) & 15; const size_t qi_ = ((size_t)ci_ * 16 + h_) * 2 + d; \
+        const bf16* sc_ = (const bf16*)(F.ws + WS_SC) + qi_ * 4096 + lane * 8; const bf16* vt_ = (const bf16*)(F.ws + WS_VTG) + qi_ * 4096 + lane * 8; \
+        const bf16* py_ = (const bf16*)(F.ws + WS_PYT) + qi_ * 4096 + nb * 1024 + lane * 8; const bf16* qy_ = (const bf16*)(F.ws + WS_QYT) + qi_ * 4096 + nb * 1024 + lane * 8; \
+        fb[0] = *(const bf16x8*)py_; fb[1] = *(const bf16x8*)(py_ + 512); fb[2] = *(const bf16x8*)qy_; fb[3] = *(const bf16x8*)(qy_ + 512); \
+        _Pragma("unroll") for (int vt4_ = 0; vt4_ < 4; ++vt4_) { fa[vt4_][0] = *(const bf16x8*)(sc_ + vt4_ * 1024); fa[vt4_][1] = *(const bf16x8*)(sc_ + vt4_ * 1024 + 512); fa[vt4_][2] = *(const bf16x8*)(vt_ + vt4_ * 1024); fa[vt4_][3] = *(const bf16x8*)(vt_ + vt4_ * 1024 + 512); } \
         const int row_ = ci_ * 64 + (tid >> 3), chn_ = 64 * h_ + (tid & 7) * 8; \
         pv = *(const u32x4*)(PS + (size_t)row_ * CSH + 2 * DA + chn_); pg = *(const u32x4*)(GATE + (size_t)row_ * DA + chn_); pb0 = BONUS[(size_t)row_ * NH + h_]; pb1 = BONUS[((size_t)M + row_) * NH + h_]; } while (0)
-    if (bx < NIT) CC_ISSUE(bx);
+#define CC_BODY(item_, fa, fb, pv, pg, pb0, pb1, next_) do { const int ci = (item_) >> 4, h = (item_) & 15, R0 = ci * 64; \
+        if (h != hcur) { hcur = h; _Pragma("unroll") for (int vtile = 0; vtile < 4; ++vtile) { gnw[vtile] = *(const f32x4*)(F.in[I_GNW] + (size_t)l * DA + 64 * h + 16 * vtile + 4 * fq); gnb[vtile] = *(const f32x4*)(F.in[I_GNB] + (size_t)l * DA + 64 * h + 16 * vtile + 4 * fq); } } \
+        f32x4 acc[4]; float s = 0.f; \
+        _Pragma("unroll") for (int vtile = 0; vtile < 4; ++vtile) { f32x4 a = F4Z; \
+            _Pragma("unroll") for (int ks = 0; ks < 4; ++ks) a = __builtin_amdgcn_mfma_f32_16x16x32_bf16(fa[vtile][ks], fb[ks], a, 0, 0, 0); \
+            acc[vtile] = a; s += (a[0] + a[1]) + (a[2] + a[3]); } \
+        const u32x4 cv = pv, cgt = pg; const float bon = pb0 + pb1; \
+        if ((next_) < NIT) CC_ISSUE((next_), fa, fb, pv, pg, pb0, pb1); \
+        s += SHX(s, 16); s += SHX(s, 32); \
+        const float mean = s * (1.0f / 64.0f); float qv = 0.f; \
+        _Pragma("unroll") for (int vtile = 0; vtile < 4; ++vtile) { acc[vtile] = acc[vtile] - mean; const f32x4 a = acc[vtile]; qv += (a[0] * a[0] + a[1] * a[1]) + (a[2] * a[2] + a[3] * a[3]); } \
+        qv += SHX(qv, 16); qv += SHX(qv, 32); \
+        const float rstd = 1.0f / sqrtf(qv * (1.0f / 64.0f) + GN_EPS); \
+        const int tau = 16 * nb + fr, pos = d ? 63 - tau : tau; \
+        LAS float* Yd = (LAS float*)(lds + d * 17408); \
+        _Pragma("unroll") for (int vtile = 0; vtile < 4; ++vtile) { const int v0 = 16 * vtile + 4 * fq; \
+            *(LAS f32x4*)(Yd + pos * LD32 + v0) = acc[vtile] * rstd * gnw[vtile] + gnb[vtile]; } \
+        LBAR(); \
+        { const int pos2 = tid >> 3, c8 = (tid & 7) * 8, row = R0 + pos2, chn = 64 * h + c8; \
+          const LAS float* Y0 = (const LAS float*)lds; const LAS float* Y1 = (const LAS float*)(lds + 17408); \
+          float v[8], gt[8], o[8]; unpack8(cv, v); unpack8(cgt, gt); \
+          const f32x4 y00 = *(const LAS f32x4*)(Y0 + pos2 * LD32 + c8), y01 = *(const LAS f32x4*)(Y0 + pos2 * LD32 + c8 + 4), y10 = *(const LAS f32x4*)(Y1 + pos2 * LD32 + c8), y11 = *(const LAS f32x4*)(Y1 + pos2 * LD32 + c8 + 4); \
+          _Pragma("unroll") for (int j = 0; j < 4; ++j) { o[j] = (y00[j] + y10[j] + bon * v[j]) * gt[j]; o[4 + j] = (y01[j] + y11[j] + bon * v[4 + j]) * gt[4 + j]; } \
+          *(u32x4*)(O + (size_t)row * D + chn) = pack8(o); } \
+        LBAR(); } while (0)
+    if (bx < NIT) CC_ISSUE(bx, fa0, fb0, pv0, pg0, pb00, pb01);
     for (int item = bx; item < NIT; item += G) {
-        const int ci = item >> 4, h = item & 15, R0 = ci * 64;
-        f32x4 acc[4]; float s = 0.f;
-#pragma unroll
-        for (int vtile = 0; vtile < 4; ++vtile) { f32x4 a = F4Z;
-#pragma unroll
-            for (int ks = 0; ks < 4; ++ks) a = __builtin_amdgcn_mfma_f32_16x16x32_bf16(fa[vtile][ks], fb[ks], a, 0, 0, 0);
-            acc[vtile] = a; s += (a[0] + a[1]) + (a[2] + a[3]); }
-        const u32x4 cv = pv, cgt = pg; const float bon = pb0 + pb1;
-        if (item + G < NIT) CC_ISSUE(item + G);
-        s += SHX(s, 16); s += SHX(s, 32);
-        const float mean = s * (1.0f / 64.0f); float qv = 0.f;
-#pragma unroll
-        for (int vtile = 0; vtile < 4; ++vtile) { acc[vtile] = acc[vtile] - mean; const f32x4 a = acc[vtile]; qv += (a[0] * a[0] + a[1] * a[1]) + (a[2] * a[2] + a[3] * a[3]); }
-        qv += SHX(qv, 16); qv += SHX(qv, 32);
-        const float rstd = 1.0f / sqrtf(qv * (1.0f / 64.0f) + GN_EPS);
-        const int tau = 16 * nb + fr, pos = d ? 63 - tau : tau;
-        LAS float* Yd = (LAS float*)(lds + d * 17408);
-#pragma unroll
-        for (int vtile = 0; vtile < 4; ++vtile) { const int v0 = 16 * vtile + 4 * fq;
-            const f32x4 gw = *(const f32x4*)(F.in[I_GNW] + (size_t)l * DA + 64 * h + v0), gb = *(const f32x4*)(F.in[I_GNB] + (size_t)l * DA + 64 * h + v0);
-            *(LAS f32x4*)(Yd + pos * LD32 + v0) = acc[vtile] * rstd * gw + gb; }
-        LBAR();
-        { const int pos2 = tid >> 3, c8 = (tid & 7) * 8, row = R0 + pos2, chn = 64 * h + c8;
-          const LAS float* Y0 = (const LAS float*)lds; const LAS float* Y1 = (const LAS float*)(lds + 17408);
-          float v[8], gt[8], o[8]; unpack8(cv, v); unpack8(cgt, gt);
-          const f32x4 y00 = *(const LAS f32x4*)(Y0 + pos2 * LD32 + c8), y01 = *(const LAS f32x4*)(Y0 + pos2 * LD32 + c8 + 4), y10 = *(const LAS f32x4*)(Y1 + pos2 * LD32 + c8), y11 = *(const LAS f32x4*)(Y1 + pos2 * LD32 + c8 + 4);
-#pragma unroll
-          for (int j = 0; j < 4; ++j) { o[j] = (y00[j] + y10[j] + bon * v[j]) * gt[j]; o[4 + j] = (y01[j] + y11[j] + bon * v[4 + j]) * gt[4 + j]; }
-          *(u32x4*)(O + (size_t)row * D + chn) = pack8(o); }
-        LBAR();
-    }
+        CC_BODY(item, fa0, fb0, pv0, pg0, pb00, pb01, item + G);
+    }
+#undef CC_BODY
 #undef CC_ISSUE
 }
 
@@ -963,28 +1042,31 @@
         for (int rep = 0; rep < ((PROBE_DUP == 7) ? 2 : 1); ++rep)
         if (IN(pb + 0)) { p_adaln(F, l, 0, xlo, xhi); } SEAM(pb + 0);
         for (int rep = 0; rep < ((PROBE_DUP == 1 || PROBE_DUP == 20) ? 2 : 1); ++rep)
-        if (IN(pb + 1)) { pg8::Gemm g{H, (const bf16*)(F.ws + WS_WIN + l * SZ_WIN), M, PINP, D}; pg8::StaticOrder S; S.init(M, PINP, F.G, F.bx);
+        if (IN(pb + 1)) { pg8::Gemm g{H, (const bf16*)(F.ws + WS_WIN + l * SZ_WIN), M, PINP, D}; pg8::StaticOrder S; { int cb_ = F.bx, cg_ = F.G; asm volatile("" : "+s"(cb_), "+s"(cg_)); S.init(M, PINP, cg_, cb_, D); }
             EpiP E{P, PINP, CSH}; pg8::gemm_phase<EpiP, pg8::StaticOrder, true, true>(F.lds, g, S, E, F.wave); } SEAM(pb + 1);
         for (int rep = 0; rep < ((PROBE_DUP == 2) ? 2 : 1); ++rep)
         if (IN(pb + 2)) { p_shift(F, l); } SEAM(pb + 2);
-        if (IN(pb + 3)) { for (int rep = 0; rep < ((PROBE_DUP == 3) ? 2 : 1); ++rep) p_chunkA(F, l); for (int rep = 0; rep < ((PROBE_DUP == 13) ? 2 : 1); ++rep) p_gmlp(F, l); } SEAM(pb + 3);
+        if (IN(pb + 3)) { for (int rep = 0; rep < ((PROBE_DUP == 3) ? 2 : 1); ++rep) p_chunkA(F, l); } SEAM(pb + 3);
         for (int rep = 0; rep < ((PROBE_DUP == 4) ? 2 : 1); ++rep)
-        if (IN(pb + 4)) { p_chunkB(F, l); } SEAM(pb + 4);
+        if (IN(pb + 4)) { p_chunkB(F, l);
+            for (int rep = 0; rep < ((PROBE_DUP == 13) ? 2 : 1); ++rep) p_gmlp(F, l, F.G > 64 ? (F.bx >= 64 ? F.bx - 64 : -1) : F.bx, F.G > 64 ? F.G - 64 : F.G); } SEAM(pb + 4);
         for (int rep = 0; rep < ((PROBE_DUP == 5) ? 2 : 1); ++rep)
         if (IN(pb + 5)) { p_chunkC(F, l); } SEAM(pb + 5);
-        if ((PROBE_DUP == 6 || PROBE_DUP == 20) && IN(pb + 6)) { pg8::Gemm g{O, (const bf16*)(F.ws + WS_WOUT + l * SZ_WOUT), M, D, D}; pg8::StaticOrder S; S.init(M, D, F.G, F.bx);
+        if ((PROBE_DUP == 6 || PROBE_DUP == 20) && IN(pb + 6)) { pg8::Gemm g{O, (const bf16*)(F.ws + WS_WOUT + l * SZ_WOUT), M, D, D}; pg8::StaticOrder S; { int cb_ = F.bx, cg_ = F.G; asm volatile("" : "+s"(cb_), "+s"(cg_)); S.init(M, D, cg_, cb_, D); }
             EpiRes E{xlo, xhi, dummy, mod + (size_t)l * 5 * MODW, 2 * D}; pg8::gemm_phase<EpiRes, pg8::StaticOrder, true, true>(F.lds, g, S, E, F.wave); }
-        if (IN(pb + 6)) { pg8::Gemm g{O, (const bf16*)(F.ws + WS_WOUT + l * SZ_WOUT), M, D, D}; pg8::StaticOrder S; S.init(M, D, F.G, F.bx);
-            EpiRes E{xlo, xhi, F.out, mod + (size_t)l * 5 * MODW, 2 * D}; pg8::gemm_phase<EpiRes, pg8::StaticOrder, true, true>(F.lds, g, S, E, F.wave); } SEAM(pb + 6);
+        if (IN(pb + 6)) { pg8::Gemm g{O, (const bf16*)(F.ws + WS_WOUT + l * SZ_WOUT), M, D, D}; pg8::FullRoundsOrder S; pg8::TailHalfOrder S2; { int cb_ = F.bx, cg_ = F.G; asm volatile("" : "+s"(cb_), "+s"(cg_)); S.init(M, D, cg_, cb_, D); S2.init(M, D, cg_, cb_, D); }
+            EpiRes E{xlo, xhi, F.out, mod + (size_t)l * 5 * MODW, 2 * D}; pg8::gemm_phase<EpiRes, pg8::FullRoundsOrder, true, true>(F.lds, g, S, E, F.wave);
+            pg8::gemm_phase<EpiRes, pg8::TailHalfOrder, true, true, true>(F.lds, g, S2, E, F.wave); } SEAM(pb + 6);
         for (int rep = 0; rep < ((PROBE_DUP == 7) ? 2 : 1); ++rep)
         if (IN(pb + 7)) { p_adaln(F, l, 1, F.out, F.out + (size_t)MCTX * D); } SEAM(pb + 7);
         for (int rep = 0; rep < ((PROBE_DUP == 8 || PROBE_DUP == 20) ? 2 : 1); ++rep)
-        if (IN(pb + 8)) { pg8::Gemm g{H, (const bf16*)(F.ws + WS_WGU + l * SZ_WGU), M, NGU, D}; pg8::StaticOrder S; S.init(M, NGU, F.G, F.bx);
+        if (IN(pb + 8)) { pg8::Gemm g{H, (const bf16*)(F.ws + WS_WGU + l * SZ_WGU), M, NGU, D}; pg8::StaticOrder S; { int cb_ = F.bx, cg_ = F.G; asm volatile("" : "+s"(cb_), "+s"(cg_)); S.init(M, NGU, cg_, cb_, D); }
             EpiSwi E{HID, DFF}; pg8::gemm_phase<EpiSwi, pg8::StaticOrder, true, true>(F.lds, g, S, E, F.wave); } SEAM(pb + 8);
-        if ((PROBE_DUP == 9 || PROBE_DUP == 20) && IN(pb + 9)) { pg8::Gemm g{HID, (const bf16*)(F.ws + WS_WD + l * SZ_WD), M, D, DFF}; pg8::StaticOrder S; S.init(M, D, F.G, F.bx);
+        if ((PROBE_DUP == 9 || PROBE_DUP == 20) && IN(pb + 9)) { pg8::Gemm g{HID, (const bf16*)(F.ws + WS_WD + l * SZ_WD), M, D, DFF}; pg8::StaticOrder S; { int cb_ = F.bx, cg_ = F.G; asm volatile("" : "+s"(cb_), "+s"(cg_)); S.init(M, D, cg_, cb_, DFF); }
             EpiRes E{F.out, F.out + (size_t)MCTX * D, dummy, mod + (size_t)l * 5 * MODW, 5 * D}; pg8::gemm_phase<EpiRes, pg8::StaticOrder, true, true>(F.lds, g, S, E, F.wave); }
-        if (IN(pb + 9)) { pg8::Gemm g{HID, (const bf16*)(F.ws + WS_WD + l * SZ_WD), M, D, DFF}; pg8::StaticOrder S; S.init(M, D, F.G, F.bx);
-            EpiRes E{F.out, F.out + (size_t)MCTX * D, F.out, mod + (size_t)l * 5 * MODW, 5 * D}; pg8::gemm_phase<EpiRes, pg8::StaticOrder, true, true>(F.lds, g, S, E, F.wave); } SEAM(pb + 9);
+        if (IN(pb + 9)) { pg8::Gemm g{HID, (const bf16*)(F.ws + WS_WD + l * SZ_WD), M, D, DFF}; pg8::FullRoundsOrder S; pg8::TailHalfOrder S2; { int cb_ = F.bx, cg_ = F.G; asm volatile("" : "+s"(cb_), "+s"(cg_)); S.init(M, D, cg_, cb_, DFF); S2.init(M, D, cg_, cb_, DFF); }
+            EpiRes E{F.out, F.out + (size_t)MCTX * D, F.out, mod + (size_t)l * 5 * MODW, 5 * D}; pg8::gemm_phase<EpiRes, pg8::FullRoundsOrder, true, true>(F.lds, g, S, E, F.wave);
+            pg8::gemm_phase<EpiRes, pg8::TailHalfOrder, true, true, true>(F.lds, g, S2, E, F.wave); } SEAM(pb + 9);
     }
     if (IN(N_PHASES - 1)) { p_final(F); }
 #undef IN
```
